# Optimization experiments

Measured on AMD Instinct MI355X. Metric: run time of the kernel, lower is better.

## Reference

```python
"""One inference step of a 4-layer hybrid autoregressive decoder trunk (YOCO-style dual path).

Layers 0..N_A-1 : HGRN2 gated linear recurrence with state expansion + SwiGLU FFN.
Layers N_A..DEPTH-1 : multi-head latent attention (DeepSeek-V3 style, decoupled rotary key) + SwiGLU FFN.
The compressed latent c_kv, the rotary key and the key/value up-projection are computed ONCE from
the residual stream after the last HGRN2 layer (including its FFN) and shared by every MLA layer;
each MLA layer owns its query-side projections and output projection.
Every sub-layer uses sandwich RMSNorm: x <- x + post_norm(f(pre_norm(x))).

Inputs:
  x_prompt        (BATCH, SEQ, D_MODEL)        new sequences, positions 0..SEQ-1
  x_sample        (DEC_BATCH, DEC_SEQ, D_MODEL) new tokens at positions PAST_LEN..PAST_LEN+DEC_SEQ-1
  state_hgrn      (N_A, DEC_BATCH, H_A, DK_A, DV_A)  recurrent state of each HGRN2 layer
  cache_kv_latent (N_POOL, PAGE_SIZE, KV_LORA)  paged, RMS-normalised latent c_kv (shared by all MLA layers)
  cache_k_rope    (N_POOL, PAGE_SIZE, ROPE_DIM) paged, rotated decoupled key (shared by all MLA layers)
  page_table      (DEC_BATCH, N_PAGES) int32    logical page -> physical page
  followed by the weights.
Output tuple:
  y_prompt          (BATCH, SEQ, D_MODEL)
  y_sample          (DEC_BATCH, DEC_SEQ, D_MODEL)
  state_hgrn_prompt (N_A, BATCH, H_A, DK_A, DV_A)      final HGRN2 states of the prompt group
  kv_latent_prompt  (BATCH, SEQ, KV_LORA)              latent rows written by the prompt group
  k_rope_prompt     (BATCH, SEQ, ROPE_DIM)             rotary key rows written by the prompt group
  state_hgrn_sample (N_A, DEC_BATCH, H_A, DK_A, DV_A)  updated HGRN2 states of the sample group
  kv_latent_sample  (DEC_BATCH, DEC_SEQ, KV_LORA)      new latent rows of the sample group
  k_rope_sample     (DEC_BATCH, DEC_SEQ, ROPE_DIM)     new rotary key rows of the sample group
"""
import math
import jax
import jax.numpy as jnp
from jax import lax

D_MODEL = 1024
BATCH = 8
SEQ = 2048
DEPTH = 4
DEC_BATCH = 128
DEC_SEQ = 1
PAST_LEN = 8192
PAGE_SIZE = 128

N_A = DEPTH // 2
N_B = DEPTH - N_A
D_A = D_MODEL
DK_A = 128
H_A = D_A // DK_A
DV_A = D_A // H_A
CHUNK_A = 32
LB_FLOOR = 1e-30
H_B = D_MODEL // 128
NOPE = 128
ROPE_DIM = 64
V_DIM = 128
Q_LORA = 384
KV_LORA = 256
ROPE_THETA = 10000.0
Q_BLOCK = 128
SCALE = (NOPE + ROPE_DIM) ** -0.5
MASK_VALUE = -1e30
D_FF = ((8 * D_MODEL // 3 + 255) // 256) * 256
EPS = 1e-6


def rmsnorm(x, gain):
    xf = x.astype(jnp.float32)
    y = xf * lax.rsqrt(jnp.mean(xf * xf, axis=-1, keepdims=True) + EPS)
    return (y * gain.astype(jnp.float32)).astype(x.dtype)


def rope(x, pos):
    half = x.shape[-1] // 2
    inv = ROPE_THETA ** (-jnp.arange(half, dtype=jnp.float32) / half)
    ang = pos.astype(jnp.float32)[:, None] * inv[None, :]
    shape = (1, x.shape[1]) + (1,) * (x.ndim - 3) + (half,)
    cos = jnp.cos(ang).reshape(shape)
    sin = jnp.sin(ang).reshape(shape)
    xf = x.astype(jnp.float32)
    x1, x2 = xf[..., :half], xf[..., half:]
    return jnp.concatenate([x1 * cos - x2 * sin, x2 * cos + x1 * sin], axis=-1).astype(x.dtype)


def swiglu(h, w_in, w_out):
    g, u = jnp.split(h @ w_in, 2, axis=-1)
    return (jax.nn.silu(g) * u) @ w_out


def hgrn_lower_bounds(lb_logits):
    p = jax.nn.softmax(lb_logits.astype(jnp.float32), axis=0)
    return jnp.cumsum(p, axis=0) - p[0:1]


def hgrn2_chunked(q, k, v, log_f, s0, chunk):
    '''S_t = diag(f_t) S_{t-1} + k_t v_t^T,  o_t = S_t^T q_t (token reads its own update).
    Chunkwise evaluation with exact per-token causality.
    q, k, log_f: (B, T, H, DK); v: (B, T, H, DV); s0: (B, H, DK, DV).'''
    B, T, H, _ = q.shape
    DV = v.shape[-1]
    n = T // chunk

    def to_chunks(a):
        return a.reshape(B, n, chunk, H, a.shape[-1]).transpose(1, 0, 3, 2, 4)

    tril = jnp.tril(jnp.ones((chunk, chunk), dtype=bool))

    def step(s, inp):
        qc, kc, vc, gc = inp
        b = jnp.cumsum(gc, axis=2)
        diff = b[:, :, :, None, :] - b[:, :, None, :, :]
        decay = jnp.where(tril[:, :, None], jnp.exp(jnp.minimum(diff, 0.0)), 0.0)
        scores = jnp.einsum('bhtk,bhsk,bhtsk->bhts', qc, kc, decay)
        o = (jnp.einsum('bhts,bhsv->bhtv', scores, vc)
             + jnp.einsum('bhtk,bhkv->bhtv', qc * jnp.exp(b), s))
        b_last = b[:, :, -1:, :]
        s = (jnp.exp(b_last[:, :, 0, :, None]) * s
             + jnp.einsum('bhsk,bhsv->bhkv', kc * jnp.exp(b_last - b), vc))
        return s, o

    s, o = lax.scan(step, s0, (to_chunks(q), to_chunks(k), to_chunks(v), to_chunks(log_f)))
    o = o.transpose(1, 0, 3, 2, 4).reshape(B, T, H, DV)
    return o, s


def hgrn2_mixer(h, s0, lb, w_in, g_norm, w_out):
    B, T, _ = h.shape
    q, fz, i, gz = jnp.split(h @ w_in, 4, axis=-1)

    def heads(a):
        return a.astype(jnp.float32).reshape(B, T, H_A, -1)

    q = jax.nn.silu(heads(q)) * (DK_A ** -0.5)
    lbh = lb.reshape(H_A, DK_A)
    log_lb = jnp.log(jnp.maximum(lbh, LB_FLOOR))
    log_f = jnp.logaddexp(log_lb, jnp.log1p(-lbh) + jax.nn.log_sigmoid(heads(fz)))
    log_f = jnp.minimum(log_f, 0.0)
    k = -jnp.expm1(log_f)
    v = heads(i)
    o, s = hgrn2_chunked(q, k, v, log_f, s0.astype(jnp.float32), math.gcd(T, CHUNK_A))
    o = o * lax.rsqrt(jnp.mean(o * o, axis=-1, keepdims=True) + EPS)
    o = o * g_norm.astype(jnp.float32).reshape(H_A, DV_A) * jax.nn.silu(heads(gz))
    return o.reshape(B, T, D_A).astype(h.dtype) @ w_out, s


def mla_shared_kv(x, pos, kv_norm, w_dkv, kv_a_norm):
    ckr = rmsnorm(x, kv_norm) @ w_dkv
    c = rmsnorm(ckr[..., :KV_LORA], kv_a_norm)
    kr = rope(ckr[..., KV_LORA:], pos)
    return c, kr


def mla_attend(q_lat, q_rope, c_all, kr_all, q_pos, k_pos):
    '''Absorbed MLA attention. q_lat (B,T,H,KV_LORA), q_rope (B,T,H,ROPE_DIM),
    c_all (B,S,KV_LORA), kr_all (B,S,ROPE_DIM). Returns latent outputs (B,T,H,KV_LORA).'''
    B, T = q_lat.shape[0], q_lat.shape[1]

    def block(qb):
        ql, qr, qp = qb
        s = (jnp.einsum('bthc,bsc->bhts', ql, c_all)
             + jnp.einsum('bthr,bsr->bhts', qr, kr_all)).astype(jnp.float32) * SCALE
        s = jnp.where(k_pos[None, None, None, :] <= qp[None, None, :, None], s, MASK_VALUE)
        p = jax.nn.softmax(s, axis=-1).astype(c_all.dtype)
        return jnp.einsum('bhts,bsc->bthc', p, c_all)

    if T > Q_BLOCK and T % Q_BLOCK == 0:
        nb = T // Q_BLOCK

        def split(a):
            return a.reshape((B, nb, Q_BLOCK) + a.shape[2:]).swapaxes(0, 1)

        out = lax.map(block, (split(q_lat), split(q_rope), q_pos.reshape(nb, Q_BLOCK)))
        return out.swapaxes(0, 1).reshape(B, T, H_B, KV_LORA)
    return block((q_lat, q_rope, q_pos))


def mla_mixer(h, pos, c_all, kr_all, k_pos, w_ukv, w_dq, q_a_norm, w_uq, w_out):
    B, T, _ = h.shape
    q = (rmsnorm(h @ w_dq, q_a_norm) @ w_uq).reshape(B, T, H_B, NOPE + ROPE_DIM)
    q_nope, q_rope = q[..., :NOPE], rope(q[..., NOPE:], pos)
    w_ukv_h = w_ukv.reshape(KV_LORA, H_B, NOPE + V_DIM)
    q_lat = jnp.einsum('bthn,chn->bthc', q_nope, w_ukv_h[..., :NOPE])
    o_lat = mla_attend(q_lat, q_rope, c_all, kr_all, pos, k_pos)
    o = jnp.einsum('bthc,chv->bthv', o_lat, w_ukv_h[..., NOPE:]).reshape(B, T, H_B * V_DIM)
    return o @ w_out


def run_trunk(x, hgrn_states, c_past, kr_past, pos,
              norm_gains, w_ffn_in, w_ffn_out, w_in_a, lb_logits, g_norm_a, w_out_a,
              kv_norm, w_dkv, kv_a_norm, w_ukv, w_dq, q_a_norm, w_uq, w_out_b):
    lb = hgrn_lower_bounds(lb_logits)
    new_states = []
    c_new = kr_new = c_all = kr_all = k_pos = None
    for l in range(DEPTH):
        g = norm_gains[l]
        h = rmsnorm(x, g[0])
        if l < N_A:
            mix, s = hgrn2_mixer(h, hgrn_states[l], lb[l], w_in_a[l], g_norm_a[l], w_out_a[l])
            new_states.append(s)
        else:
            if l == N_A:
                c_new, kr_new = mla_shared_kv(x, pos, kv_norm, w_dkv, kv_a_norm)
                if c_past is None:
                    c_all, kr_all, k_pos = c_new, kr_new, pos
                else:
                    past_len = c_past.shape[1]
                    c_all = jnp.concatenate([c_past.astype(c_new.dtype), c_new], axis=1)
                    kr_all = jnp.concatenate([kr_past.astype(kr_new.dtype), kr_new], axis=1)
                    k_pos = jnp.concatenate([jnp.arange(past_len, dtype=jnp.int32), pos])
            j = l - N_A
            mix = mla_mixer(h, pos, c_all, kr_all, k_pos, w_ukv, w_dq[j], q_a_norm[j], w_uq[j], w_out_b[j])
        x = x + rmsnorm(mix, g[1])
        x = x + rmsnorm(swiglu(rmsnorm(x, g[2]), w_ffn_in[l], w_ffn_out[l]), g[3])
    return x, jnp.stack(new_states), c_new, kr_new


def setup_inputs(seed: int = 0) -> dict:
    key = jax.random.key(seed)
    ks = jax.random.split(key, 24)
    f32 = jnp.float32

    def nrm(k, shape, fan_in):
        return jax.random.normal(k, shape, f32) * (fan_in ** -0.5)

    def gain(k, shape):
        return 1.0 + 0.05 * jax.random.normal(k, shape, f32)

    n_pages = PAST_LEN // PAGE_SIZE
    n_used = DEC_BATCH * n_pages
    n_pool = n_used + max(1, n_used // 4)
    page_table = jax.random.permutation(ks[5], n_pool)[:n_used].reshape(DEC_BATCH, n_pages).astype(jnp.int32)

    return {
        'x_prompt': jax.random.normal(ks[0], (BATCH, SEQ, D_MODEL), f32),
        'x_sample': jax.random.normal(ks[1], (DEC_BATCH, DEC_SEQ, D_MODEL), f32),
        'state_hgrn': 0.3 * jax.random.normal(ks[2], (N_A, DEC_BATCH, H_A, DK_A, DV_A), f32),
        'cache_kv_latent': jax.random.normal(ks[3], (n_pool, PAGE_SIZE, KV_LORA), f32),
        'cache_k_rope': jax.random.normal(ks[4], (n_pool, PAGE_SIZE, ROPE_DIM), f32),
        'page_table': page_table,
        'norm_gains': gain(ks[6], (DEPTH, 4, D_MODEL)),
        'w_ffn_in': nrm(ks[7], (DEPTH, D_MODEL, 2 * D_FF), D_MODEL),
        'w_ffn_out': nrm(ks[8], (DEPTH, D_FF, D_MODEL), D_FF),
        'w_in_a': nrm(ks[9], (N_A, D_MODEL, 4 * D_A), D_MODEL),
        'lb_logits': 0.5 * jax.random.normal(ks[10], (N_A, D_A), f32),
        'g_norm_a': gain(ks[11], (N_A, D_A)),
        'w_out_a': nrm(ks[12], (N_A, D_A, D_MODEL), D_A),
        'kv_norm': gain(ks[13], (D_MODEL,)),
        'w_dkv': nrm(ks[14], (D_MODEL, KV_LORA + ROPE_DIM), D_MODEL),
        'kv_a_norm': gain(ks[15], (KV_LORA,)),
        'w_ukv': nrm(ks[16], (KV_LORA, H_B * (NOPE + V_DIM)), KV_LORA),
        'w_dq': nrm(ks[17], (N_B, D_MODEL, Q_LORA), D_MODEL),
        'q_a_norm': gain(ks[18], (N_B, Q_LORA)),
        'w_uq': nrm(ks[19], (N_B, Q_LORA, H_B * (NOPE + ROPE_DIM)), Q_LORA),
        'w_out_b': nrm(ks[20], (N_B, H_B * V_DIM, D_MODEL), H_B * V_DIM),
    }


def reference(x_prompt, x_sample, state_hgrn, cache_kv_latent, cache_k_rope, page_table,
              norm_gains, w_ffn_in, w_ffn_out, w_in_a, lb_logits, g_norm_a, w_out_a,
              kv_norm, w_dkv, kv_a_norm, w_ukv, w_dq, q_a_norm, w_uq, w_out_b):
    weights = (norm_gains, w_ffn_in, w_ffn_out, w_in_a, lb_logits, g_norm_a, w_out_a,
               kv_norm, w_dkv, kv_a_norm, w_ukv, w_dq, q_a_norm, w_uq, w_out_b)
    pos_p = jnp.arange(x_prompt.shape[1], dtype=jnp.int32)
    s0_p = jnp.zeros((N_A, x_prompt.shape[0], H_A, DK_A, DV_A), jnp.float32)
    y_p, st_p, c_p, kr_p = run_trunk(x_prompt, s0_p, None, None, pos_p, *weights)
    db, n_pages = page_table.shape
    past_len = n_pages * cache_kv_latent.shape[1]
    c_past = cache_kv_latent[page_table].reshape(db, past_len, KV_LORA)
    kr_past = cache_k_rope[page_table].reshape(db, past_len, ROPE_DIM)
    pos_s = past_len + jnp.arange(x_sample.shape[1], dtype=jnp.int32)
    y_s, st_s, c_s, kr_s = run_trunk(x_sample, state_hgrn, c_past, kr_past, pos_s, *weights)
    return (y_p, y_s, st_p, c_p, kr_p, st_s, c_s, kr_s)
```

## Files before the change

### kernel.hip

```cpp
#include <hip/hip_runtime.h>
#include <cstdio>
#include <cstdint>
#include <math.h>
#define GAS __attribute__((address_space(1)))
#define LAS __attribute__((address_space(3)))
typedef unsigned short bf16;
typedef unsigned v4u __attribute__((ext_vector_type(4)));
typedef unsigned v2u __attribute__((ext_vector_type(2)));
typedef float f32x4 __attribute__((ext_vector_type(4)));
typedef short bf16x8 __attribute__((ext_vector_type(8)));
constexpr int NWAVES = 8, NTHR = 512;
constexpr int D = 1024, BATCH = 8, SEQ = 2048, MP = BATCH * SEQ, DB = 128, M = MP + DB;
constexpr int HA = 8, DK = 128, DV = 128;
constexpr int QL = 384, KVL = 256;
constexpr int PAST = 8192, PAGE = 128, NPAGES = PAST / PAGE;
constexpr int DFF = 2816;
constexpr float EPS = 1e-6f;
constexpr float QSCALE = 0.07216878364870322f * 1.4426950408889634f;
constexpr int QCP = 768;
constexpr int SCP = PAST + 64;

constexpr size_t MiB = 1u << 20;
constexpr size_t WS_CTL = 0, CTL_BYTES = 1 * MiB;
constexpr size_t WS_WIN   = 1 * MiB;
constexpr size_t WS_WOUTA = WS_WIN + 2 * (size_t)4096 * 1024 * 2;
constexpr size_t WS_WFIN  = WS_WOUTA + 2 * (size_t)1024 * 1024 * 2;
constexpr size_t WS_WFOUT = WS_WFIN + 4 * (size_t)5632 * 1024 * 2;
constexpr size_t WS_WDQ0  = WS_WFOUT + 4 * (size_t)1024 * 2816 * 2;
constexpr size_t WS_WDQ1  = WS_WDQ0 + (size_t)768 * 1024 * 2;
constexpr size_t WS_WUQ   = WS_WDQ1 + (size_t)512 * 1024 * 2;
constexpr size_t WS_WUKV  = WS_WUQ + 2 * (size_t)1536 * 384 * 2;
constexpr size_t WS_WUKVN = WS_WUKV + (size_t)2048 * 256 * 2;
constexpr size_t WS_WOUTB = WS_WUKVN + (size_t)256 * 2048 * 2;
constexpr size_t WS_CS    = WS_WOUTB + 2 * (size_t)1024 * 1024 * 2;
constexpr size_t WS_LBT   = WS_CS + (size_t)2049 * 64 * 4 + 256;
constexpr size_t WS_HN    = ((WS_LBT + 2 * 1024 * 2 * 4 + 4095) / 4096) * 4096;
constexpr size_t WS_QB    = WS_HN + (size_t)M * 1024 * 2;
constexpr size_t WS_VB    = WS_QB + (size_t)M * 1024 * 2;
constexpr size_t WS_GATE  = WS_VB + (size_t)M * 1024 * 2;
constexpr size_t WS_GB    = WS_GATE + (size_t)M * 1024 * 2;
constexpr size_t WS_OG    = WS_GB + (size_t)M * 1024 * 4;
constexpr size_t WS_MIX   = WS_OG + (size_t)M * 1024 * 2;
constexpr size_t WS_ACT   = WS_MIX + (size_t)M * 1024 * 4;
constexpr size_t WS_QC    = WS_ACT + (size_t)M * 2816 * 2;
constexpr size_t WS_QAN   = WS_QC + (size_t)M * QCP * 4;
constexpr size_t WS_CB    = WS_QAN + (size_t)M * 384 * 2;
constexpr size_t WS_KRB   = WS_CB + (size_t)M * 256 * 2;
constexpr size_t WS_QN    = WS_KRB + (size_t)MP * 64 * 2;
constexpr size_t WS_QR    = WS_QN + (size_t)M * 1024 * 2;
constexpr size_t WS_KN    = WS_QR + (size_t)M * 512 * 2;
constexpr size_t WS_VV    = WS_KN + (size_t)MP * 1024 * 2;
constexpr size_t WS_SC    = WS_VV + (size_t)MP * 1024 * 2;
constexpr size_t WS_PART  = WS_SC + (size_t)DB * 8 * SCP * 4;
constexpr size_t WS_PML   = WS_PART + (size_t)DB * 2 * 8 * 256 * 4;
constexpr size_t WS_QLAT  = WS_PML + (size_t)DB * 2 * 8 * 2 * 4;
constexpr size_t WS_END   = WS_QLAT + (size_t)DB * 8 * 320 * 4;
constexpr int CW_BAR = 4096;
constexpr int RING_BYTES = 131072, MISC_OFF = RING_BYTES + 320, LDS_BYTES = 147456;

__device__ __forceinline__ float bf2f(unsigned b) { return __uint_as_float(b << 16); }
__device__ __forceinline__ unsigned f2bf(float f) { unsigned u = __float_as_uint(f); return (u + 0x7fffu + ((u >> 16) & 1u)) >> 16; }
__device__ __forceinline__ unsigned pk2(float lo, float hi) { return f2bf(lo) | (f2bf(hi) << 16); }
typedef __bf16 bf16x2_t __attribute__((ext_vector_type(2)));
typedef float f32x2_t __attribute__((ext_vector_type(2)));
__device__ __forceinline__ unsigned cvtpk(float lo, float hi) { const f32x2_t v = {lo, hi}; const bf16x2_t b = __builtin_convertvector(v, bf16x2_t); return __builtin_bit_cast(unsigned, b); }
#define LDS_WAIT() asm volatile("s_waitcnt lgkmcnt(0)" ::: "memory")
__device__ __forceinline__ int lane_id_v() { int l; asm volatile("v_mbcnt_lo_u32_b32 %0, -1, 0\n\tv_mbcnt_hi_u32_b32 %0, -1, %0" : "=v"(l)); return l; }
__device__ __forceinline__ float shx(float v, int mask, int lane) { return __int_as_float(__builtin_amdgcn_ds_bpermute((lane ^ mask) << 2, __float_as_int(v))); }
__device__ __forceinline__ float wave_sum(float v) {
    const int lane = lane_id_v();
#pragma unroll
    for (int o = 1; o < 64; o <<= 1) v += shx(v, o, lane);
    return v;
}
__device__ __forceinline__ float wave_max(float v) {
    const int lane = lane_id_v();
#pragma unroll
    for (int o = 1; o < 64; o <<= 1) v = fmaxf(v, shx(v, o, lane));
    return v;
}
namespace pg8 {
#define PG8_LAS __attribute__((address_space(3)))
typedef unsigned short bf16_t;
typedef short bf16x8 __attribute__((ext_vector_type(8)));
typedef float f32x4 __attribute__((ext_vector_type(4)));
typedef unsigned u32x4 __attribute__((ext_vector_type(4)));
constexpr int BM = 256, BK = 64, HALF = 128, HTB = HALF * BK * 2  , STAGE_BYTES = 8 * HTB, NXCD = 8, WGM = 8;

__host__ __device__ __forceinline__ int lds_byte(int r, int c) { const int st = (r >> 4) * 2 + (c >> 5), rr = r & 15, cc = c & 31, ob = rr * 64 + cc * 2; return st * 1024 + (ob ^ (((ob >> 9) & 1) << 5)); }
__host__ __device__ __forceinline__ void stage_rc(int b, int& R, int& C) { const int st = b / 1024, sb = b % 1024, swz = sb ^ (((sb >> 9) & 1) << 5); R = (st >> 1) * 16 + swz / 64; C = (st & 1) * 32 + (swz % 64) / 2; }
__host__ __device__ __forceinline__ int perm32(int rho) { const int n = rho >> 4, i = rho & 15; return 8 * (i >> 2) + 4 * n + (i & 3); }

struct Unit { int pm, pn; };
struct Gemm { const bf16_t* A; const bf16_t* Bt; int M, N, K; };

struct StaticOrder {
    int nM, nN, nwg, G, c;
    __host__ __device__ void init(int M, int N, int G_, int c_) { nM = M / BM; nN = N / BM; nwg = nM * nN; G = G_; c = c_; }
    __host__ __device__ bool next(int i, Unit& u) const {
        const long L = (long)i * G + c; if (L >= nwg) return false;
        int wgid = (int)L; { const int q = nwg / NXCD, r = nwg % NXCD, xcd = wgid % NXCD, off = wgid / NXCD; wgid = (xcd < r ? xcd * (q + 1) : r * (q + 1) + (xcd - r) * q) + off; }
        const int nig = WGM * nN, gid = wgid / nig, fm = gid * WGM, gsz = (nM - fm) < WGM ? (nM - fm) : WGM;
        u.pm = fm + ((wgid % nig) % gsz); u.pn = (wgid % nig) / gsz; return true;
    }
    __device__ __forceinline__ void a_ready(const Unit&) const {}
    __device__ __forceinline__ void done(const Unit&) const {}
};

__device__ __forceinline__ unsigned cvt_pk_bf16(float lo, float hi) { unsigned r; asm volatile("v_cvt_pk_bf16_f32 %0, %1, %2" : "=v"(r) : "v"(lo), "v"(hi)); return r; }
typedef float f32x2 __attribute__((ext_vector_type(2)));
__device__ __forceinline__ float silu_fast(float x) { return x * __builtin_amdgcn_rcpf(1.0f + __expf(-x)); }
__device__ __forceinline__ float logf_gate(float z, float log_lb, float l1p) {
    const float lsig = fminf(z, 0.f) - __logf(1.0f + __expf(-fabsf(z)));
    const float bb = l1p + lsig;
    const float mx = fmaxf(log_lb, bb), mn = fminf(log_lb, bb);
    return fminf(mx + __logf(1.0f + __expf(mn - mx)), 0.f);
}
struct EpiF32 {
    static constexpr bool PERM = false, AFTER_DRAIN = false;
    float* C; int ldc;
    __device__ __forceinline__ void operator()(const f32x4 (&acc)[2][2][4][2], const Unit& u, int wr, int wc, int fr_, int fq_) const {
        const int ln_ = lane_id_v(); const int fr = ln_ & 15, fq = ln_ >> 4;
        const int row0 = u.pm * BM + wr * 64 + fr, col0 = u.pn * BM + wc * 32 + 4 * fq;
#pragma unroll
        for (int ai = 0; ai < 2; ++ai)
#pragma unroll
            for (int m = 0; m < 4; ++m) { float* rowp = C + (size_t)(row0 + ai * HALF + m * 16) * ldc + col0;
#pragma unroll
                for (int bj = 0; bj < 2; ++bj)
#pragma unroll
                    for (int n = 0; n < 2; ++n) *(f32x4*)(rowp + bj * HALF + n * 16) = acc[ai][bj][m][n]; }
    }
};
struct EpiBf16Split {
    static constexpr bool PERM = true, AFTER_DRAIN = false;
    bf16_t* O; int ldc; int split_cols; size_t split_stride;
    __device__ __forceinline__ void operator()(const f32x4 (&acc)[2][2][4][2], const Unit& u, int wr, int wc, int fr_, int fq_) const {
        const int ln_ = lane_id_v(); const int fr = ln_ & 15, fq = ln_ >> 4;
        const int row0 = u.pm * BM + wr * 64 + fr; int colt = u.pn * BM; bf16_t* base = O;
        if (split_cols) { const int t = colt / split_cols; base += (size_t)t * split_stride; colt -= t * split_cols; }
        const int col0 = colt + wc * 32 + 8 * fq;
#pragma unroll
        for (int ai = 0; ai < 2; ++ai)
#pragma unroll
            for (int m = 0; m < 4; ++m) { bf16_t* rowp = base + (size_t)(row0 + ai * HALF + m * 16) * ldc + col0;
#pragma unroll
                for (int bj = 0; bj < 2; ++bj) { const f32x4 v0 = acc[ai][bj][m][0], v1 = acc[ai][bj][m][1];
                    u32x4 w; w.x = cvt_pk_bf16(v0[0], v0[1]); w.y = cvt_pk_bf16(v0[2], v0[3]); w.z = cvt_pk_bf16(v1[0], v1[1]); w.w = cvt_pk_bf16(v1[2], v1[3]);
                    *(u32x4*)(rowp + bj * HALF) = w; } }
    }
};
struct EpiHgrnIn {
    static constexpr bool PERM = true, AFTER_DRAIN = false;
    unsigned char* ws; int layer;
    __device__ __forceinline__ void operator()(const f32x4 (&acc)[2][2][4][2], const Unit& u, int wr, int wc, int fr_, int fq_) const {
        const int ln_ = lane_id_v(); const int fr = ln_ & 15, fq = ln_ >> 4;
        const int row0 = u.pm * BM + wr * 64 + fr; const int type = u.pn >> 2; const int cl0 = (u.pn & 3) * 256 + wc * 32 + 8 * fq;
        if (type == 1) {
            const float* lbt = (const float*)(ws + WS_LBT) + (size_t)layer * 2048; float* GB = (float*)(ws + WS_GB);
#pragma unroll
            for (int bj = 0; bj < 2; ++bj) {
                const int cl = cl0 + bj * HALF;
                f32x4 t0 = *(const f32x4*)(lbt + 2 * cl), t1 = *(const f32x4*)(lbt + 2 * cl + 4), t2 = *(const f32x4*)(lbt + 2 * cl + 8), t3 = *(const f32x4*)(lbt + 2 * cl + 12);
#pragma unroll
                for (int ai = 0; ai < 2; ++ai)
#pragma unroll
                    for (int m = 0; m < 4; ++m) {
                        const f32x4 v0 = acc[ai][bj][m][0], v1 = acc[ai][bj][m][1]; f32x4 o0, o1;
                        o0[0] = logf_gate(v0[0], t0[0], t0[1]); o0[1] = logf_gate(v0[1], t0[2], t0[3]); o0[2] = logf_gate(v0[2], t1[0], t1[1]); o0[3] = logf_gate(v0[3], t1[2], t1[3]);
                        o1[0] = logf_gate(v1[0], t2[0], t2[1]); o1[1] = logf_gate(v1[1], t2[2], t2[3]); o1[2] = logf_gate(v1[2], t3[0], t3[1]); o1[3] = logf_gate(v1[3], t3[2], t3[3]);
                        float* p = GB + (size_t)(row0 + ai * HALF + m * 16) * 1024 + cl;
                        *(f32x4*)p = o0; *(f32x4*)(p + 4) = o1;
                    }
            }
        } else {
            bf16_t* dst = (bf16_t*)(ws + (type == 0 ? WS_QB : (type == 2 ? WS_VB : WS_GATE)));
#pragma unroll
            for (int ai = 0; ai < 2; ++ai)
#pragma unroll
                for (int m = 0; m < 4; ++m)
#pragma unroll
                    for (int bj = 0; bj < 2; ++bj) {
                        f32x4 v0 = acc[ai][bj][m][0], v1 = acc[ai][bj][m][1];
                        if (type == 0) {
#pragma unroll
                            for (int j = 0; j < 4; ++j) { v0[j] = silu_fast(v0[j]) * 0.08838834764831845f; v1[j] = silu_fast(v1[j]) * 0.08838834764831845f; }
                        } else if (type == 3) {
#pragma unroll
                            for (int j = 0; j < 4; ++j) { v0[j] = silu_fast(v0[j]); v1[j] = silu_fast(v1[j]); }
                        }
                        u32x4 w; w.x = cvt_pk_bf16(v0[0], v0[1]); w.y = cvt_pk_bf16(v0[2], v0[3]); w.z = cvt_pk_bf16(v1[0], v1[1]); w.w = cvt_pk_bf16(v1[2], v1[3]);
                        *(u32x4*)(dst + (size_t)(row0 + ai * HALF + m * 16) * 1024 + cl0 + bj * HALF) = w;
                    }
        }
    }
};
struct EpiSwiglu {
    static constexpr bool PERM = true, AFTER_DRAIN = false;
    bf16_t* ACT; int ldc;
    __device__ __forceinline__ void operator()(const f32x4 (&acc)[2][2][4][2], const Unit& u, int wr, int wc, int fr_, int fq_) const {
        const int ln_ = lane_id_v(); const int fr = ln_ & 15, fq = ln_ >> 4;
        const int row0 = u.pm * BM + wr * 64 + fr, col0 = u.pn * HALF + wc * 32 + 8 * fq;
#pragma unroll
        for (int ai = 0; ai < 2; ++ai)
#pragma unroll
            for (int m = 0; m < 4; ++m) {
                f32x4 r0, r1;
#pragma unroll
                for (int j = 0; j < 4; ++j) { r0[j] = silu_fast(acc[ai][0][m][0][j]) * acc[ai][1][m][0][j]; r1[j] = silu_fast(acc[ai][0][m][1][j]) * acc[ai][1][m][1][j]; }
                u32x4 w; w.x = cvt_pk_bf16(r0[0], r0[1]); w.y = cvt_pk_bf16(r0[2], r0[3]); w.z = cvt_pk_bf16(r1[0], r1[1]); w.w = cvt_pk_bf16(r1[2], r1[3]);
                *(u32x4*)(ACT + (size_t)(row0 + ai * HALF + m * 16) * ldc + col0) = w;
            }
    }
};
struct EpiRope {
    static constexpr bool PERM = true, AFTER_DRAIN = false;
    unsigned char* ws;
    __device__ __forceinline__ void operator()(const f32x4 (&acc)[2][2][4][2], const Unit& u, int wr, int wc, int fr_, int fq_) const {
        const int ln_ = lane_id_v(); const int fr = ln_ & 15, fq = ln_ >> 4;
        const int row0 = u.pm * BM + wr * 64 + fr;
        {
            bf16_t* QR = (bf16_t*)(ws + WS_QR); const float* CS = (const float*)(ws + WS_CS);
            const int rc0 = u.pn * BM + wc * 32 + 8 * fq;
#pragma unroll
            for (int ai = 0; ai < 2; ++ai)
#pragma unroll
                for (int m = 0; m < 4; ++m) { const int row = row0 + ai * HALF + m * 16; const int pos = row & 2047;
#pragma unroll
                    for (int bj = 0; bj < 2; ++bj) { const int rc = rc0 + bj * HALF; const int i0 = (rc & 63) >> 1;
                        const float* cp = CS + (size_t)(pos * 32 + i0) * 2;
                        u32x4 w;
                        { const f32x4 cc = *(const f32x4*)cp; const f32x4 v0 = acc[ai][bj][m][0];
                          w.x = cvt_pk_bf16(v0[0] * cc[0] - v0[1] * cc[1], v0[1] * cc[0] + v0[0] * cc[1]);
                          w.y = cvt_pk_bf16(v0[2] * cc[2] - v0[3] * cc[3], v0[3] * cc[2] + v0[2] * cc[3]); }
                        asm volatile("" ::: "memory");
                        { const f32x4 cc = *(const f32x4*)(cp + 4); const f32x4 v1 = acc[ai][bj][m][1];
                          w.z = cvt_pk_bf16(v1[0] * cc[0] - v1[1] * cc[1], v1[1] * cc[0] + v1[0] * cc[1]);
                          w.w = cvt_pk_bf16(v1[2] * cc[2] - v1[3] * cc[3], v1[3] * cc[2] + v1[2] * cc[3]); }
                        *(u32x4*)(QR + (size_t)row * 512 + rc) = w;
                        asm volatile("" ::: "memory"); } }
        }
    }
};
template <class Epi, class Sched, bool ALIGN_EPI = false, bool SP2 = false>
__device__ __forceinline__ void gemm_phase(PG8_LAS unsigned char* lds, const Gemm g, const Sched& S, const Epi& E, const int tid_in) {
    int tid_o = tid_in; asm volatile("" : "+v"(tid_o));
    const int tid = tid_o, wid = __builtin_amdgcn_readfirstlane(tid >> 6), lane = tid & 63, wr = wid >> 2, wc = wid & 3, fr = lane & 15, fq = lane >> 4;
    const int K = g.K, nt = K / BK;
    unsigned voffA[2], voffB[2];
#pragma unroll
    for (int i = 0; i < 2; ++i) { int R, C; stage_rc(tid * 16 + i * 8192, R, C); const int Rb = Epi::PERM ? ((R & ~31) + perm32(R & 31)) : R;
        voffA[i] = (unsigned)(R * K + C) * 2u; voffB[i] = (unsigned)(Rb * K + C) * 2u; }
    const size_t kstep = (size_t)(BK * 2);
    const size_t hstep = (size_t)HALF * K * 2;
    const size_t tstep = 2 * hstep;
    const unsigned ldsw = (unsigned)wid * 1024u;
    const int aoff = lds_byte(wr * 64 + fr, fq * 8), boff = lds_byte(wc * 32 + fr, fq * 8);
#define PG8_SA(b, h) (((b) * 2 + (h)) * HTB)
#define PG8_SB(b, h) ((4 + (b) * 2 + (h)) * HTB)
#define PG8_STAGE(bufoff, gbase, voff) do { _Pragma("unroll") for (int _i = 0; _i < 2; ++_i) \
        __builtin_amdgcn_global_load_lds((const unsigned*)((const char*)(gbase) + (voff)[_i]), (PG8_LAS unsigned*)(lds + (bufoff) + ldsw + _i * 8192), 16, 0, 0); } while (0)
#define PG8_LDA(dst, b, h) do { _Pragma("unroll") for (int m = 0; m < 4; ++m) _Pragma("unroll") for (int k = 0; k < 2; ++k) dst[m][k] = *(const PG8_LAS bf16x8*)(lds + PG8_SA(b, h) + aoff + m * 2048 + k * 1024); } while (0)
#define PG8_LDB(dst, b, h) do { _Pragma("unroll") for (int n = 0; n < 2; ++n) _Pragma("unroll") for (int k = 0; k < 2; ++k) dst[n][k] = *(const PG8_LAS bf16x8*)(lds + PG8_SB(b, h) + boff + n * 2048 + k * 1024); } while (0)
#define PG8_MMA(ai, bj, At, Bt) do { __builtin_amdgcn_s_setprio(1); _Pragma("unroll") for (int m = 0; m < 4; ++m) _Pragma("unroll") for (int n = 0; n < 2; ++n) _Pragma("unroll") for (int k = 0; k < 2; ++k) \
        acc[ai][bj][m][n] = __builtin_amdgcn_mfma_f32_16x16x32_bf16(Bt[n][k], At[m][k], acc[ai][bj][m][n], 0, 0, 0); __builtin_amdgcn_s_setprio(0); } while (0)
#define PG8_WAIT_V(n) asm volatile("s_waitcnt vmcnt(" #n ")" ::: "memory")
#define PG8_WAIT_L(n) asm volatile("s_waitcnt lgkmcnt(" #n ")" ::: "memory")
#define PG8_BAR __builtin_amdgcn_s_barrier()
#define PG8_SCHED __builtin_amdgcn_sched_barrier(0)
    Unit cur, nxt; int ui = 0;
    if (!S.next(0, cur)) return;
    f32x4 acc[2][2][4][2];
#pragma unroll
    for (int a = 0; a < 2; ++a)
#pragma unroll
        for (int b = 0; b < 2; ++b)
#pragma unroll
            for (int m = 0; m < 4; ++m)
#pragma unroll
                for (int n = 0; n < 2; ++n) acc[a][b][m][n] = (f32x4){0.f, 0.f, 0.f, 0.f};
    bf16x8 At[4][2], B0[2][2], B1[2][2];
    const char* cA = (const char*)g.A + (size_t)cur.pm * tstep; const char* cB = (const char*)g.Bt + (size_t)cur.pn * tstep;
    S.a_ready(cur);
    if constexpr (SP2) {
        PG8_STAGE(PG8_SB(0, 0), cB, voffB); PG8_STAGE(PG8_SB(0, 1), cB + hstep, voffB); PG8_STAGE(PG8_SA(0, 0), cA, voffA); PG8_STAGE(PG8_SA(0, 1), cA + hstep, voffA);
        if (wr == 1) PG8_BAR;
        PG8_WAIT_V(2); PG8_BAR;
        PG8_STAGE(PG8_SB(1, 0), cB + kstep, voffB); PG8_STAGE(PG8_SA(1, 0), cA + kstep, voffA); PG8_STAGE(PG8_SB(1, 1), cB + hstep + kstep, voffB);
        PG8_WAIT_V(6); PG8_BAR;
    } else {
        PG8_STAGE(PG8_SB(0, 0), cB, voffB); PG8_STAGE(PG8_SA(0, 0), cA, voffA); PG8_STAGE(PG8_SB(0, 1), cB + hstep, voffB); PG8_STAGE(PG8_SA(0, 1), cA + hstep, voffA);
        if (wr == 1) PG8_BAR;
        PG8_WAIT_V(4); PG8_BAR;
        PG8_STAGE(PG8_SB(1, 0), cB + kstep, voffB); PG8_STAGE(PG8_SA(1, 0), cA + kstep, voffA); PG8_STAGE(PG8_SB(1, 1), cB + hstep + kstep, voffB);
        PG8_WAIT_V(6); PG8_BAR;
    }
    for (;;) {
        const bool has_next = S.next(ui + 1, nxt);
        const char* nA = has_next ? (const char*)g.A + (size_t)nxt.pm * tstep : cA; const char* nB = has_next ? (const char*)g.Bt + (size_t)nxt.pn * tstep : cB;
        for (int t = 0; t < nt; t += 2) {
            const bool last = (t == nt - 2);
            const char* a1 = cA + (size_t)(t + 1) * kstep;
            const char* a2 = last ? nA : cA + (size_t)(t + 2) * kstep; const char* b2 = last ? nB : cB + (size_t)(t + 2) * kstep;
            const char* a3 = a2 + kstep; const char* b3 = b2 + kstep;
            if (last && has_next) S.a_ready(nxt);
            if constexpr (SP2) {
            PG8_LDB(B0, 0, 0); PG8_LDB(B1, 0, 1); PG8_SCHED; PG8_LDA(At, 0, 0); PG8_STAGE(PG8_SA(1, 1), a1 + hstep, voffA);
            PG8_WAIT_V(8); PG8_WAIT_L(0); PG8_BAR; PG8_MMA(0, 0, At, B0); PG8_MMA(0, 1, At, B1); PG8_BAR; PG8_SCHED;
            PG8_LDA(At, 0, 1); PG8_STAGE(PG8_SB(0, 0), b2, voffB); PG8_STAGE(PG8_SB(0, 1), b2 + hstep, voffB); PG8_STAGE(PG8_SA(0, 0), a2, voffA);
            PG8_WAIT_V(8); PG8_WAIT_L(0); PG8_BAR; PG8_MMA(1, 0, At, B0); PG8_MMA(1, 1, At, B1); PG8_BAR; PG8_SCHED;
            PG8_LDB(B0, 1, 0); PG8_LDB(B1, 1, 1); PG8_SCHED; PG8_LDA(At, 1, 0); PG8_STAGE(PG8_SA(0, 1), a2 + hstep, voffA);
            PG8_WAIT_V(8); PG8_WAIT_L(0); PG8_BAR; PG8_MMA(0, 0, At, B0); PG8_MMA(0, 1, At, B1); PG8_BAR; PG8_SCHED;
            PG8_LDA(At, 1, 1); PG8_STAGE(PG8_SB(1, 0), b3, voffB); PG8_STAGE(PG8_SB(1, 1), b3 + hstep, voffB); PG8_STAGE(PG8_SA(1, 0), a3, voffA);
            PG8_WAIT_V(8); PG8_WAIT_L(0); PG8_BAR; PG8_MMA(1, 0, At, B0); PG8_MMA(1, 1, At, B1); PG8_BAR; PG8_SCHED;
            } else {
            PG8_LDB(B0, 0, 0); PG8_SCHED; PG8_LDA(At, 0, 0); PG8_STAGE(PG8_SA(1, 1), a1 + hstep, voffA);
            PG8_WAIT_L(8); PG8_BAR; PG8_WAIT_L(0); PG8_MMA(0, 0, At, B0); PG8_BAR; PG8_SCHED;
            PG8_LDB(B1, 0, 1); PG8_STAGE(PG8_SB(0, 0), b2, voffB);
            PG8_BAR; PG8_WAIT_L(0); PG8_MMA(0, 1, At, B1); PG8_BAR;
            PG8_LDA(At, 0, 1); PG8_STAGE(PG8_SA(0, 0), a2, voffA);
            PG8_BAR; PG8_WAIT_L(0); PG8_MMA(1, 0, At, B0); PG8_BAR; PG8_SCHED;
            PG8_STAGE(PG8_SB(0, 1), b2 + hstep, voffB);
            PG8_WAIT_V(6); PG8_BAR; PG8_MMA(1, 1, At, B1); PG8_BAR;
            PG8_LDB(B0, 1, 0); PG8_SCHED; PG8_LDA(At, 1, 0); PG8_STAGE(PG8_SA(0, 1), a2 + hstep, voffA);
            PG8_WAIT_L(8); PG8_BAR; PG8_WAIT_L(0); PG8_MMA(0, 0, At, B0); PG8_BAR; PG8_SCHED;
            PG8_LDB(B1, 1, 1); PG8_STAGE(PG8_SB(1, 0), b3, voffB);
            PG8_BAR; PG8_WAIT_L(0); PG8_MMA(0, 1, At, B1); PG8_BAR;
            PG8_LDA(At, 1, 1); PG8_STAGE(PG8_SA(1, 0), a3, voffA);
            PG8_BAR; PG8_WAIT_L(0); PG8_MMA(1, 0, At, B0); PG8_BAR; PG8_SCHED;
            PG8_STAGE(PG8_SB(1, 1), b3 + hstep, voffB);
            PG8_WAIT_V(6); PG8_BAR; PG8_MMA(1, 1, At, B1); PG8_BAR;
            }
        }
        if constexpr (ALIGN_EPI) { if (wr == 0) PG8_BAR; }
        if constexpr (!Epi::AFTER_DRAIN) { E(acc, cur, wr, wc, fr, fq); S.done(cur); }
        if (!has_next) break;
#pragma unroll
        for (int a = 0; a < 2; ++a)
#pragma unroll
            for (int b = 0; b < 2; ++b)
#pragma unroll
                for (int m = 0; m < 4; ++m)
#pragma unroll
                    for (int n = 0; n < 2; ++n) acc[a][b][m][n] = (f32x4){0.f, 0.f, 0.f, 0.f};
        cur = nxt; cA = nA; cB = nB; ++ui;
        if constexpr (ALIGN_EPI) { if (wr == 1) PG8_BAR; }
    }
    PG8_WAIT_V(0);
    if constexpr (!ALIGN_EPI) { if (wr == 0) PG8_BAR; }
    PG8_BAR;
    if constexpr (Epi::AFTER_DRAIN) { E.fused(acc, cur, wr, wc, fr, fq, lds, wid, lane); S.done(cur); }
#undef PG8_SA
#undef PG8_SB
#undef PG8_STAGE
#undef PG8_LDA
#undef PG8_LDB
#undef PG8_MMA
#undef PG8_WAIT_V
#undef PG8_WAIT_L
#undef PG8_BAR
#undef PG8_SCHED
}
}
#define XB_TMO      128
#define XB_XCNT(j)  (256  + 64 * (j))
#define XB_XSUB(j)  (1280 + 64 * (j))
#define XB_XGEN(j)  (2304 + 64 * (j))
#define XB_TOP      3328
#define XB_TOPGEN   3392
#define XCD_BAR_WORDS 3456
#define XB_SPIN_CAP (1u << 18)

__device__ __forceinline__ unsigned xb_ld(unsigned* p)              { return __hip_atomic_load(p, __ATOMIC_RELAXED, __HIP_MEMORY_SCOPE_AGENT); }
__device__ __forceinline__ unsigned xb_add(unsigned* p, unsigned v) { return __hip_atomic_fetch_add(p, v, __ATOMIC_RELAXED, __HIP_MEMORY_SCOPE_AGENT); }
__device__ __forceinline__ unsigned xb_xcc_id() { return (unsigned)__builtin_amdgcn_s_getreg((3 << 11) | 20) & 0xFu; }
#define XB_SPIN(cond, bar) do { unsigned _sp = 0; while (cond) { __builtin_amdgcn_s_sleep(1); \
    if ((++_sp & 255u) == 0u) { if (xb_ld(&(bar)[XB_TMO])) break; if (_sp > XB_SPIN_CAP) { atomicAdd(&(bar)[XB_TMO], 1u); break; } } } } while (0)

struct XcdBarrier {
    int wave; unsigned* bar; unsigned x;
    volatile LAS unsigned* st;
};

__device__ __forceinline__ bool xb_thread0(int wave) { return wave == 0 && lane_id_v() == 0; }
__device__ __forceinline__ XcdBarrier xcd_barrier_post(unsigned* bar, volatile LAS unsigned* st, int wave) {
    XcdBarrier b; b.wave = wave; b.bar = bar; b.x = xb_xcc_id(); b.st = st;
    if (xb_thread0(wave)) (void)xb_add(&bar[XB_XCNT(b.x)], 1u);
    return b;
}
__device__ __forceinline__ void xcd_barrier_complete(unsigned* bar, unsigned x, unsigned& nloc, unsigned& nx) {
    const unsigned G = gridDim.x * gridDim.y * gridDim.z;
    unsigned sum, cnt, mine, sp = 0u;
    for (;;) {
        sum = 0u; cnt = 0u; mine = 0u;
#pragma unroll
        for (unsigned j = 0; j < 16; ++j) { const unsigned c = xb_ld(&bar[XB_XCNT(j)]); sum += c; cnt += (c > 0u) ? 1u : 0u; mine = (j == x) ? c : mine; }
        if (sum == G) break;
        __builtin_amdgcn_s_sleep(1);
        if ((++sp & 255u) == 0u) { if (xb_ld(&bar[XB_TMO])) break; if (sp > XB_SPIN_CAP) { atomicAdd(&bar[XB_TMO], 1u); break; } }
    }
    nloc = mine > 0u ? mine : 1u; nx = cnt > 0u ? cnt : 1u;
}

__device__ __forceinline__ void xcd_barrier(const XcdBarrier& b) {
    asm volatile("s_waitcnt vmcnt(0)" ::: "memory");
    __syncthreads();
    if (xb_thread0(b.wave)) {
        unsigned* bar = b.bar; asm volatile("" : "+s"(bar));
        __builtin_amdgcn_s_waitcnt(0);
        unsigned nloc = b.st[0], nx = b.st[1];
        if (nloc == 0u) { unsigned xo = b.x; asm volatile("" : "+s"(xo)); xcd_barrier_complete(bar, xo, nloc, nx); b.st[0] = nloc; b.st[1] = nx; }
        const unsigned old = xb_add(&bar[XB_XSUB(b.x)], 1u);
        const unsigned gen = old / nloc;
        if (old + 1u == (gen + 1u) * nloc) {
            __builtin_amdgcn_fence(__ATOMIC_RELEASE, "agent");
            asm volatile("s_waitcnt vmcnt(0)" ::: "memory");
            const unsigned og = xb_add(&bar[XB_TOP], 1u);
            const unsigned tg = og / nx;
            if (og + 1u == (tg + 1u) * nx) xb_add(&bar[XB_TOPGEN], 1u);
            else XB_SPIN(xb_ld(&bar[XB_TOPGEN]) == tg, bar);
            __builtin_amdgcn_fence(__ATOMIC_ACQUIRE, "agent");
            xb_add(&bar[XB_XGEN(b.x)], 1u);
            asm volatile("s_waitcnt vmcnt(0)" ::: "memory");
        } else {
            XB_SPIN(xb_ld(&bar[XB_XGEN(b.x)]) == gen, bar);
            __builtin_amdgcn_fence(__ATOMIC_ACQUIRE, "agent");
            asm volatile("s_waitcnt vmcnt(0)" ::: "memory");
        }
    }
    __syncthreads();
}
template <int NT> __device__ __forceinline__ void sg_tile(const bf16* A, int r0, const bf16* Bt, const int (&nrow)[NT], int K, int lane, f32x4 (&acc)[NT]) {
    const bf16* ap = A + (size_t)(r0 + (lane & 15)) * K + 8 * (lane >> 4);
    const bf16* bp[NT];
#pragma unroll
    for (int t = 0; t < NT; ++t) bp[t] = Bt + (size_t)(nrow[t] + (lane & 15)) * K + 8 * (lane >> 4);
#pragma unroll 4
    for (int k = 0; k < K; k += 32) {
        const bf16x8 av = *(const bf16x8*)(ap + k);
#pragma unroll
        for (int t = 0; t < NT; ++t) { const bf16x8 bv = *(const bf16x8*)(bp[t] + k); acc[t] = __builtin_amdgcn_mfma_f32_16x16x32_bf16(av, bv, acc[t], 0, 0, 0); }
    }
}
__device__ __forceinline__ void sg_hgrn_in(const bf16* HN, const bf16* Wt, bf16* QB, float* GB, bf16* VB, bf16* GATE, const float* lbt, int gw, int NGW, int lane) {
    const bf16* A = HN + (size_t)MP * 1024;
    for (int tile = gw; tile < 8 * 256; tile += NGW) {
        const int mt = tile & 7, nt = tile >> 3; const int nrow[1] = {nt * 16}; f32x4 acc[1] = {{0.f, 0.f, 0.f, 0.f}};
        sg_tile<1>(A, mt * 16, Wt, nrow, 1024, lane, acc);
        const int col = nt * 16 + (lane & 15), type = col >> 10, c = col & 1023;
        const float llb = lbt[2 * c], l1p = lbt[2 * c + 1];
#pragma unroll
        for (int reg = 0; reg < 4; ++reg) {
            const size_t o = (size_t)(MP + mt * 16 + 4 * (lane >> 4) + reg) * 1024 + c; const float x = acc[0][reg];
            if (type == 0) QB[o] = (bf16)f2bf(pg8::silu_fast(x) * 0.08838834764831845f);
            else if (type == 1) GB[o] = pg8::logf_gate(x, llb, l1p);
            else if (type == 2) VB[o] = (bf16)f2bf(x);
            else GATE[o] = (bf16)f2bf(pg8::silu_fast(x));
        }
    }
}
__device__ __forceinline__ void sg_f32(const bf16* Abuf, int K, const bf16* Wt, int N, float* C, int ldc, int gw, int NGW, int lane) {
    const bf16* A = Abuf + (size_t)MP * K;
    for (int tile = gw; tile < 8 * (N / 16); tile += NGW) {
        const int mt = tile & 7, nt = tile >> 3; const int nrow[1] = {nt * 16}; f32x4 acc[1] = {{0.f, 0.f, 0.f, 0.f}};
        sg_tile<1>(A, mt * 16, Wt, nrow, K, lane, acc);
#pragma unroll
        for (int reg = 0; reg < 4; ++reg) C[(size_t)(MP + mt * 16 + 4 * (lane >> 4) + reg) * ldc + nt * 16 + (lane & 15)] = acc[0][reg];
    }
}
__device__ __forceinline__ void sg_swiglu(const bf16* HN, const bf16* Wt, bf16* ACT, int gw, int NGW, int lane) {
    const bf16* A = HN + (size_t)MP * 1024;
    for (int tile = gw; tile < 8 * (DFF / 16); tile += NGW) {
        const int mt = tile & 7, nt = tile >> 3, j0 = nt * 16; const int ng = 256 * (j0 >> 7) + (j0 & 127); const int nrow[2] = {ng, ng + 128};
        f32x4 acc[2] = {{0.f, 0.f, 0.f, 0.f}, {0.f, 0.f, 0.f, 0.f}};
        sg_tile<2>(A, mt * 16, Wt, nrow, 1024, lane, acc);
#pragma unroll
        for (int reg = 0; reg < 4; ++reg) ACT[(size_t)(MP + mt * 16 + 4 * (lane >> 4) + reg) * DFF + j0 + (lane & 15)] = (bf16)f2bf(pg8::silu_fast(acc[0][reg]) * acc[1][reg]);
    }
}
__device__ __forceinline__ void sg_uq(const bf16* QAN, const bf16* Wt, bf16* QN, bf16* QR, const float* CS, int gw, int NGW, int lane) {
    const bf16* A = QAN + (size_t)MP * QL;
    for (int tile = gw; tile < 8 * (1536 / 16); tile += NGW) {
        const int mt = tile & 7, nt = tile >> 3; const int nrow[1] = {nt * 16}; f32x4 acc[1] = {{0.f, 0.f, 0.f, 0.f}};
        sg_tile<1>(A, mt * 16, Wt, nrow, QL, lane, acc);
        const int col = nt * 16 + (lane & 15);
#pragma unroll
        for (int reg = 0; reg < 4; ++reg) {
            const int row = MP + mt * 16 + 4 * (lane >> 4) + reg; const float x = acc[0][reg]; const float partner = shx(x, 1, lane);
            if (col < 1024) QN[(size_t)row * 1024 + col] = (bf16)f2bf(x);
            else { const int rc = col - 1024, h = rc >> 6, ii = rc & 63, i = ii >> 1; const float cs = CS[(size_t)(2048 * 32 + i) * 2], sn = CS[(size_t)(2048 * 32 + i) * 2 + 1];
                float o; int ref;
                if ((ii & 1) == 0) { o = x * cs - partner * sn; ref = i; } else { o = x * cs + partner * sn; ref = 32 + i; }
                QR[(size_t)row * 512 + h * 64 + ref] = (bf16)f2bf(o); }
        }
    }
}

__device__ __forceinline__ int maprow(int kind, int j) {
    if (kind == 1) { if (j < DFF) return 256 * (j >> 7) + (j & 127); const int jj = j - DFF; return 256 * (jj >> 7) + 128 + (jj & 127); }
    if (kind == 2) return 384 + j;
    if (kind == 3) { const int h = j / 192, n = j - h * 192; if (n < 128) return h * 128 + n; const int i = n - 128; return 1024 + h * 64 + (i < 32 ? 2 * i : 2 * (i - 32) + 1); }
    if (kind == 4) { const int h = j >> 8, n = j & 255; return n < 128 ? h * 128 + n : 1024 + h * 128 + (n - 128); }
    return j;
}
__device__ __forceinline__ void cvt_item(const float* W, int K, int N, bf16* WT, int kind, const float* gain, float scale, LAS float* scr, int item, int lane) {
    const int nblk = N / 32, kb = item / nblk, nb = item - kb * nblk, k0 = 64 * kb, n0 = 32 * nb;
#pragma unroll 8
    for (int i = 0; i < 32; ++i) { const int kk = 2 * i + (lane >> 5); const float g = gain ? gain[k0 + kk] * scale : scale;
        scr[kk * 33 + (lane & 31)] = W[(size_t)(k0 + kk) * N + n0 + (lane & 31)] * g; }
    LDS_WAIT(); asm volatile("" ::: "memory");
    const int c = lane & 7;
#pragma unroll
    for (int j = 0; j < 4; ++j) { const int n = (lane >> 3) + 8 * j; const LAS float* s = scr + (8 * c) * 33 + n;
        v4u o; o.x = pk2(s[0 * 33], s[1 * 33]); o.y = pk2(s[2 * 33], s[3 * 33]); o.z = pk2(s[4 * 33], s[5 * 33]); o.w = pk2(s[6 * 33], s[7 * 33]);
        *(v4u*)(WT + (size_t)maprow(kind, n0 + n) * K + k0 + 8 * c) = o; }
    LDS_WAIT(); asm volatile("" ::: "memory");
}
__device__ __forceinline__ void row_resid_norm(const float* mix, float* X, const float* gain, bf16* HN, int lane) {
    const f32x4* mr = (const f32x4*)mix + lane; f32x4* xr = (f32x4*)X + lane; const f32x4* gr = (const f32x4*)gain + lane;
    f32x4 v[4]; float s = 0.f;
#pragma unroll
    for (int j = 0; j < 4; ++j) { v[j] = mr[64 * j]; s += (v[j][0] * v[j][0] + v[j][1] * v[j][1]) + (v[j][2] * v[j][2] + v[j][3] * v[j][3]); }
    const float r = rsqrtf(wave_sum(s) * (1.f / 1024.f) + EPS); float s2 = 0.f;
#pragma unroll
    for (int j = 0; j < 4; ++j) { const f32x4 x = xr[64 * j] + v[j] * r * gr[64 * j]; xr[64 * j] = x; v[j] = x; s2 += (x[0] * x[0] + x[1] * x[1]) + (x[2] * x[2] + x[3] * x[3]); }
    const float r2 = rsqrtf(wave_sum(s2) * (1.f / 1024.f) + EPS);
    v2u* o8 = (v2u*)HN + lane;
#pragma unroll
    for (int j = 0; j < 4; ++j) { v2u w; w.x = pk2(v[j][0] * r2, v[j][1] * r2); w.y = pk2(v[j][2] * r2, v[j][3] * r2); o8[64 * j] = w; }
}
__device__ __forceinline__ void hgrn_naive_phase(const bf16* QB, const float* GB, const bf16* VB, const bf16* GATE, const float* gnorm, const float* s0, float* st_p, float* st_s, bf16* OG,
                                                 LAS unsigned char* lds, int wg, int G, int tid) {
    LAS float* sq = (LAS float*)lds; LAS float* sf = sq + 128; LAS float* sk = sf + 128; LAS float* red = sk + 128;
    const int dv = tid & 127; const bool active = tid < 128;
    for (int unit = wg; unit < 64 + DB * HA; unit += G) {
        const bool prompt = unit < 64; const int uu = prompt ? unit : unit - 64; const int seq = uu >> 3, h = uu & 7;
        const int T = prompt ? SEQ : 1; const int row0 = prompt ? seq * SEQ : MP + seq;
        const size_t sb = ((size_t)seq * HA + h) * DK * DV;
        float S[128];
#pragma unroll
        for (int k = 0; k < 128; ++k) S[k] = (!prompt && active) ? s0[sb + (size_t)k * DV + dv] : 0.f;
        for (int t = 0; t < T; ++t) {
            const size_t o = (size_t)(row0 + t) * 1024 + h * 128 + dv;
            __syncthreads();
            float v = 0.f;
            if (active) { sq[dv] = bf2f(QB[o]); const float lf = GB[o]; sf[dv] = expf(lf); sk[dv] = -expm1f(lf); v = bf2f(VB[o]); }
            __syncthreads();
            float ov = 0.f;
            if (active) {
#pragma unroll
                for (int k = 0; k < 128; ++k) { S[k] = sf[k] * S[k] + sk[k] * v; ov += sq[k] * S[k]; }
            }
            const float ss = wave_sum(ov * ov);
            if (active && (tid & 63) == 0) red[tid >> 6] = ss;
            __syncthreads();
            if (active) { const float r = rsqrtf((red[0] + red[1]) * (1.f / 128.f) + EPS); OG[o] = (bf16)f2bf(ov * r * gnorm[h * 128 + dv] * bf2f(GATE[o])); }
        }
        if (active) { float* so = (prompt ? st_p : st_s) + sb;
#pragma unroll
            for (int k = 0; k < 128; ++k) so[(size_t)k * DV + dv] = S[k]; }
    }
}
__device__ __forceinline__ void attn_naive_phase(const bf16* QN, const bf16* QR, const bf16* KN, const bf16* KRB, const bf16* VV, bf16* O, LAS unsigned char* lds, int wg, int G, int tid) {
    LAS float* sc = (LAS float*)lds;
    LAS float* red = sc + SEQ;
    LAS float* part = red + 16;
    const int g16 = tid >> 4, l16 = tid & 15, wave = tid >> 6;
    for (int unit = wg; unit < BATCH * 8 * SEQ; unit += G) {
        const int t = unit & (SEQ - 1), h = (unit >> 11) & 7, b = unit >> 14; const size_t row = (size_t)b * SEQ + t;
        const v4u qa = *(const v4u*)(QN + row * 1024 + h * 128 + 8 * l16); const v2u qb = *(const v2u*)(QR + row * 512 + h * 64 + 4 * l16);
        float qf[12];
        qf[0] = bf2f(qa.x & 0xffff); qf[1] = bf2f(qa.x >> 16); qf[2] = bf2f(qa.y & 0xffff); qf[3] = bf2f(qa.y >> 16); qf[4] = bf2f(qa.z & 0xffff); qf[5] = bf2f(qa.z >> 16); qf[6] = bf2f(qa.w & 0xffff); qf[7] = bf2f(qa.w >> 16);
        qf[8] = bf2f(qb.x & 0xffff); qf[9] = bf2f(qb.x >> 16); qf[10] = bf2f(qb.y & 0xffff); qf[11] = bf2f(qb.y >> 16);
        __syncthreads();
        float mx = -1e30f;
        for (int s = g16; s <= t; s += 32) {
            const size_t kr = (size_t)b * SEQ + s;
            const v4u ka = *(const v4u*)(KN + kr * 1024 + h * 128 + 8 * l16); const v2u kb = *(const v2u*)(KRB + kr * 64 + 4 * l16);
            float d = qf[0] * bf2f(ka.x & 0xffff) + qf[1] * bf2f(ka.x >> 16) + qf[2] * bf2f(ka.y & 0xffff) + qf[3] * bf2f(ka.y >> 16) + qf[4] * bf2f(ka.z & 0xffff) + qf[5] * bf2f(ka.z >> 16) + qf[6] * bf2f(ka.w & 0xffff) + qf[7] * bf2f(ka.w >> 16)
                    + qf[8] * bf2f(kb.x & 0xffff) + qf[9] * bf2f(kb.x >> 16) + qf[10] * bf2f(kb.y & 0xffff) + qf[11] * bf2f(kb.y >> 16);
            { const int ln = tid & 63; d += shx(d, 1, ln); d += shx(d, 2, ln); d += shx(d, 4, ln); d += shx(d, 8, ln); }
            if (l16 == 0) sc[s] = d;
            mx = fmaxf(mx, d);
        }
        mx = wave_max(mx);
        if ((tid & 63) == 0) red[wave] = mx;
        __syncthreads();
        mx = fmaxf(fmaxf(fmaxf(red[0], red[1]), fmaxf(red[2], red[3])), fmaxf(fmaxf(red[4], red[5]), fmaxf(red[6], red[7])));
        float sum = 0.f;
        for (int s = tid; s <= t; s += NTHR) { const float p = exp2f(sc[s] - mx); sc[s] = p; sum += p; }
        sum = wave_sum(sum);
        if ((tid & 63) == 0) red[8 + wave] = sum;
        __syncthreads();
        sum = ((red[8] + red[9]) + (red[10] + red[11])) + ((red[12] + red[13]) + (red[14] + red[15]));
        const int d = tid & 127, pt = tid >> 7;
        float o = 0.f;
        for (int s = pt; s <= t; s += 4) o += sc[s] * bf2f(VV[((size_t)b * SEQ + s) * 1024 + h * 128 + d]);
        part[pt * 128 + d] = o;
        __syncthreads();
        if (pt == 0) O[row * 1024 + h * 128 + d] = (bf16)f2bf(((part[d] + part[128 + d]) + (part[256 + d] + part[384 + d])) / sum);
    }
}
__device__ __forceinline__ void decode_naive_phase(const bf16* QN, const bf16* QR, const bf16* WUKVN, const bf16* WUKV, const float* cache_c, const float* cache_kr, const int* page_table,
                                                   const float* c_s, const float* kr_s, float* SC, bf16* O, LAS unsigned char* lds, int wg, int G, int tid) {
    LAS float* ql = (LAS float*)lds;
    LAS float* qr = ql + 8 * 256;
    LAS float* red = qr + 8 * 64;
    LAS float* smx = red + 64;
    LAS float* ssum = smx + 8;
    LAS float* part = ssum + 8;
    const int lane = tid & 63, wave = tid >> 6;
    for (int b = wg; b < DB; b += G) {
        const size_t row = (size_t)MP + b;
        __syncthreads();
        { const int c = tid & 255, hh = tid >> 8;
            for (int h = hh * 4; h < hh * 4 + 4; ++h) { float a = 0.f;
                for (int n = 0; n < 128; ++n) a += bf2f(QN[row * 1024 + h * 128 + n]) * bf2f(WUKVN[(size_t)c * 2048 + h * 256 + n]);
                ql[h * 256 + c] = a; } }
        qr[tid] = bf2f(QR[row * 512 + tid]);
        __syncthreads();
        float* sc = SC + (size_t)b * 8 * SCP;
        float mx[8];
#pragma unroll
        for (int h = 0; h < 8; ++h) mx[h] = -1e30f;
        for (int s = wave; s <= PAST; s += NWAVES) {
            const float* cp; const float* kp;
            if (s < PAST) { const int pg = page_table[b * NPAGES + (s >> 7)]; cp = cache_c + ((size_t)pg * PAGE + (s & 127)) * 256; kp = cache_kr + ((size_t)pg * PAGE + (s & 127)) * 64; }
            else { cp = c_s + (size_t)b * 256; kp = kr_s + (size_t)b * 64; }
            const f32x4 cv = *(const f32x4*)(cp + 4 * lane); const float kv = kp[lane];
#pragma unroll
            for (int h = 0; h < 8; ++h) {
                const f32x4 q4 = *(const LAS f32x4*)(ql + h * 256 + 4 * lane);
                float d = (q4[0] * cv[0] + q4[1] * cv[1]) + (q4[2] * cv[2] + q4[3] * cv[3]) + qr[h * 64 + lane] * kv;
                d = wave_sum(d);
                if (lane == 0) sc[(size_t)h * SCP + s] = d;
                mx[h] = fmaxf(mx[h], d);
            }
        }
#pragma unroll
        for (int h = 0; h < 8; ++h) if (lane == 0) red[h * 8 + wave] = mx[h];
        asm volatile("s_waitcnt vmcnt(0)" ::: "memory");
        __syncthreads();
        if (tid < 8) { float m = red[tid * 8]; for (int w = 1; w < 8; ++w) m = fmaxf(m, red[tid * 8 + w]); smx[tid] = m; }
        __syncthreads();
#pragma unroll
        for (int h = 0; h < 8; ++h) {
            float sum = 0.f; const float m = smx[h];
            for (int s = tid; s <= PAST; s += NTHR) { const float p = exp2f(sc[(size_t)h * SCP + s] - m); sc[(size_t)h * SCP + s] = p; sum += p; }
            sum = wave_sum(sum);
            if (lane == 0) red[h * 8 + wave] = sum;
        }
        asm volatile("s_waitcnt vmcnt(0)" ::: "memory");
        __syncthreads();
        if (tid < 8) { float m = 0.f; for (int w = 0; w < 8; ++w) m += red[tid * 8 + w]; ssum[tid] = m; }
        __syncthreads();
        { const int c = tid & 255, pt = tid >> 8;
            float a[8];
#pragma unroll
            for (int h = 0; h < 8; ++h) a[h] = 0.f;
            for (int s = pt; s <= PAST; s += 2) {
                float cv;
                if (s < PAST) { const int pg = page_table[b * NPAGES + (s >> 7)]; cv = cache_c[((size_t)pg * PAGE + (s & 127)) * 256 + c]; }
                else cv = c_s[(size_t)b * 256 + c];
#pragma unroll
                for (int h = 0; h < 8; ++h) a[h] += sc[(size_t)h * SCP + s] * cv;
            }
#pragma unroll
            for (int h = 0; h < 8; ++h) part[(pt * 8 + h) * 256 + c] = a[h];
        }
        __syncthreads();
        for (int i = tid; i < 8 * 256; i += NTHR) { const int h = i >> 8; ql[i] = (part[i] + part[8 * 256 + i]) / ssum[h]; }
        __syncthreads();
        for (int idx = tid; idx < 1024; idx += NTHR) {
            const int h = idx >> 7; const bf16* w = WUKV + (size_t)(1024 + idx) * 256; float a = 0.f;
            for (int c = 0; c < 256; ++c) a += ql[h * 256 + c] * bf2f(w[c]);
            O[row * 1024 + idx] = (bf16)f2bf(a);
        }
    }
}
typedef float f32x16 __attribute__((ext_vector_type(16)));
__device__ __forceinline__ void attn_prompt_phase(const bf16* QN, const bf16* QR, const bf16* KN, const bf16* KRB, const bf16* VT, bf16* O, LAS unsigned char* lds, int wg, int G, int tid) {
    constexpr int KP = 400, VP = 136, KTB = 64 * KP, VTB = 128 * VP, BUFB = KTB + VTB;
    const int lane = tid & 63, wave = __builtin_amdgcn_readfirstlane(tid >> 6), r32 = lane & 31, hh = lane >> 5;
    const int c0 = tid, c1 = tid + 512;
    for (int unit = wg; unit < 256; unit += G) {
        const int bh = unit >> 2, pr = unit & 3, b = bh >> 3, h = bh & 7;
        for (int half = 0; half < 2; ++half) {
            const int qb = half ? 7 - pr : pr; const int ntiles = 4 * (qb + 1); const int q0 = 256 * qb + 32 * wave;
            const size_t qrow = (size_t)b * SEQ + q0 + r32;
            bf16x8 Qf[12];
#pragma unroll
            for (int ks = 0; ks < 8; ++ks) Qf[ks] = *(const bf16x8*)(QN + qrow * 1024 + h * 128 + 16 * ks + 8 * hh);
#pragma unroll
            for (int ks = 0; ks < 4; ++ks) Qf[8 + ks] = *(const bf16x8*)(QR + qrow * 512 + h * 64 + 16 * ks + 8 * hh);
            f32x16 Oa[4];
#pragma unroll
            for (int nb = 0; nb < 4; ++nb)
#pragma unroll
                for (int i = 0; i < 16; ++i) Oa[nb][i] = 0.f;
            float m = -1e30f, l = 0.f;
            v4u sk0, sk1, skr, sv0, sv1;
#define ATT_LOAD(kt) do { const size_t key0 = (size_t)b * SEQ + 64 * (kt); \
                sk0 = *(const v4u*)(KN + (key0 + (c0 >> 4)) * 1024 + h * 128 + (c0 & 15) * 8); sk1 = *(const v4u*)(KN + (key0 + (c1 >> 4)) * 1024 + h * 128 + (c1 & 15) * 8); \
                skr = *(const v4u*)(KRB + (key0 + (tid >> 3)) * 64 + (tid & 7) * 8); \
                sv0 = *(const v4u*)(VT + (size_t)(h * 128 + (c0 >> 3)) * MP + key0 + (c0 & 7) * 8); sv1 = *(const v4u*)(VT + (size_t)(h * 128 + (c1 >> 3)) * MP + key0 + (c1 & 7) * 8); } while (0)
#define ATT_WRITE(bi) do { LAS unsigned char* base = lds + (bi) * BUFB; \
                *(LAS v4u*)(base + (c0 >> 4) * KP + (c0 & 15) * 16) = sk0; *(LAS v4u*)(base + (c1 >> 4) * KP + (c1 & 15) * 16) = sk1; *(LAS v4u*)(base + (tid >> 3) * KP + 256 + (tid & 7) * 16) = skr; \
                { LAS v2u* p = (LAS v2u*)(base + KTB + (c0 >> 3) * VP + (c0 & 7) * 16); p[0] = (v2u){sv0.x, sv0.y}; p[1] = (v2u){sv0.z, sv0.w}; } \
                { LAS v2u* p = (LAS v2u*)(base + KTB + (c1 >> 3) * VP + (c1 & 7) * 16); p[0] = (v2u){sv1.x, sv1.y}; p[1] = (v2u){sv1.z, sv1.w}; } } while (0)
            ATT_LOAD(0); ATT_WRITE(0);
            __syncthreads();
            for (int kt = 0; kt < ntiles; ++kt) {
                if (kt + 1 < ntiles) ATT_LOAD(kt + 1);
                if (64 * kt <= q0 + 31) {
                    const LAS unsigned char* kb_ = lds + (kt & 1) * BUFB; const LAS unsigned char* vb_ = kb_ + KTB;
                    for (int kb = 0; kb < 2; ++kb) {
                        if (64 * kt + 32 * kb > q0 + 31) break;
                        f32x16 X;
#pragma unroll
                        for (int i = 0; i < 16; ++i) X[i] = 0.f;
                        const LAS unsigned char* kp = kb_ + (32 * kb + r32) * KP + hh * 16;
#pragma unroll
                        for (int ks = 0; ks < 12; ++ks) {
                            const bf16x8 kf = *(const LAS bf16x8*)(kp + ks * 32);
                            X = __builtin_amdgcn_mfma_f32_32x32x16_bf16(kf, Qf[ks], X, 0, 0, 0);
                            if ((ks & 3) == 3) asm volatile("" ::: "memory");
                        }
                        if (64 * kt + 32 * kb + 31 > q0) {
                            const int qi = q0 + r32, kbase = 64 * kt + 32 * kb + 4 * hh;
#pragma unroll
                            for (int i = 0; i < 16; ++i) { const int kr = kbase + (i & 3) + 8 * (i >> 2); if (kr > qi) X[i] = -1e30f; }
                        }
                        float mx = X[0];
#pragma unroll
                        for (int i = 1; i < 16; ++i) mx = fmaxf(mx, X[i]);
                        mx = fmaxf(mx, shx(mx, 32, lane));
                        const float mn = fmaxf(m, mx), alpha = __builtin_amdgcn_exp2f(m - mn); m = mn;
                        float ls = 0.f;
#pragma unroll
                        for (int i = 0; i < 16; ++i) { X[i] = __builtin_amdgcn_exp2f(X[i] - mn); ls += X[i]; }
                        l = l * alpha + ls;
                        if (__any(alpha != 1.0f)) {
#pragma unroll
                            for (int nb = 0; nb < 4; ++nb)
#pragma unroll
                                for (int i = 0; i < 16; ++i) Oa[nb][i] *= alpha;
                        }
                        bf16x8 Pf[2];
#pragma unroll
                        for (int s = 0; s < 2; ++s) {
                            v4u w0;
                            w0.x = cvtpk(X[8 * s + 0], X[8 * s + 1]); w0.y = cvtpk(X[8 * s + 2], X[8 * s + 3]); w0.z = cvtpk(X[8 * s + 4], X[8 * s + 5]); w0.w = cvtpk(X[8 * s + 6], X[8 * s + 7]);
                            Pf[s] = __builtin_bit_cast(bf16x8, w0);
                        }
                        const LAS unsigned char* vp0 = vb_ + r32 * VP + (32 * kb + 4 * hh) * 2;
#pragma unroll
                        for (int nb = 0; nb < 4; ++nb) {
#pragma unroll
                            for (int s = 0; s < 2; ++s) {
                                const LAS unsigned char* vp = vp0 + 32 * nb * VP + 32 * s;
                                const v2u a0 = *(const LAS v2u*)vp, a1 = *(const LAS v2u*)(vp + 16);
                                const v4u av = (v4u){a0.x, a0.y, a1.x, a1.y};
                                Oa[nb] = __builtin_amdgcn_mfma_f32_32x32x16_bf16(__builtin_bit_cast(bf16x8, av), Pf[s], Oa[nb], 0, 0, 0);
                            }
                            if (nb & 1) asm volatile("" ::: "memory");
                        }
                    }
                }
                if (kt + 1 < ntiles) ATT_WRITE((kt + 1) & 1);
                __syncthreads();
            }
#undef ATT_LOAD
#undef ATT_WRITE
            l += shx(l, 32, lane);
            const float inv = 1.0f / l;
            bf16* orow = O + qrow * 1024 + h * 128;
#pragma unroll
            for (int nb = 0; nb < 4; ++nb)
#pragma unroll
                for (int g = 0; g < 4; ++g) {
                    v2u w; w.x = pk2(Oa[nb][4 * g + 0] * inv, Oa[nb][4 * g + 1] * inv); w.y = pk2(Oa[nb][4 * g + 2] * inv, Oa[nb][4 * g + 3] * inv);
                    *(v2u*)(orow + 32 * nb + 8 * g + 4 * hh) = w;
                }
        }
    }
}
typedef float f32x4v __attribute__((ext_vector_type(4)));
__device__ __forceinline__ void hgrn_phase(const bf16* QB, const float* GB, const bf16* VB, const bf16* GATE, const float* gnorm, const float* s0, float* st_p, float* st_s, bf16* OG,
                                           LAS unsigned char* lds, int wg, int G, int tid) {
    constexpr int QDP = 272, TP = 80;
    const int lane = tid & 63, wave = __builtin_amdgcn_readfirstlane(tid >> 6), l15 = lane & 15, q4 = lane >> 4;
    if (wg < 64) {
        LAS unsigned char* QD = lds; LAS unsigned char* KD = QD + 32 * QDP; LAS unsigned char* KLT = KD + 32 * QDP; LAS unsigned char* VTt = KLT + 128 * TP; LAS unsigned char* AM = VTt + 128 * TP;
        LAS float* Dv = (LAS float*)(AM + 32 * TP); LAS float* tot = Dv + 128; LAS float* ssq = tot + 512;
        const int kc = tid & 127, tg = tid >> 7;
        for (int unit = wg; unit < 64; unit += G) {
            const int b = unit >> 3, h = unit & 7; const size_t row0 = (size_t)b * SEQ;
            f32x4v S[8];
#pragma unroll
            for (int kt = 0; kt < 8; ++kt) S[kt] = (f32x4v){0.f, 0.f, 0.f, 0.f};
            const float gn = gnorm[h * 128 + 16 * wave + l15];
            float gr[8]; unsigned qr[8], vr[8];
#define HG_LOAD(c) do { _Pragma("unroll") for (int i = 0; i < 8; ++i) { const size_t o_ = (row0 + 32 * (c) + 8 * tg + i) * 1024 + h * 128 + kc; gr[i] = GB[o_]; qr[i] = QB[o_]; vr[i] = VB[o_]; } } while (0)
            HG_LOAD(0);
            for (int c = 0; c < SEQ / 32; ++c) {
                float p[8]; p[0] = gr[0];
#pragma unroll
                for (int i = 1; i < 8; ++i) p[i] = p[i - 1] + gr[i];
                tot[tg * 128 + kc] = p[7];
                __syncthreads();
                float off = 0.f, blast = 0.f;
#pragma unroll
                for (int j = 0; j < 4; ++j) { const float tv = tot[j * 128 + kc]; blast += tv; if (j < tg) off += tv; }
                float kl[8];
#pragma unroll
                for (int i = 0; i < 8; ++i) {
                    const float bc = off + p[i], e = __expf(bc), kk = -expm1f(gr[i]);
                    const float qd = bf2f(qr[i]) * e, kd = kk * __expf(-fmaxf(bc, -80.f)); kl[i] = kk * __expf(blast - bc);
                    *(LAS bf16*)(QD + (8 * tg + i) * QDP + kc * 2) = (bf16)f2bf(qd);
                    *(LAS bf16*)(KD + (8 * tg + i) * QDP + kc * 2) = (bf16)f2bf(kd);
                }
                *(LAS v4u*)(KLT + kc * TP + tg * 16) = (v4u){pk2(kl[0], kl[1]), pk2(kl[2], kl[3]), pk2(kl[4], kl[5]), pk2(kl[6], kl[7])};
                *(LAS v4u*)(VTt + kc * TP + tg * 16) = (v4u){vr[0] | (vr[1] << 16), vr[2] | (vr[3] << 16), vr[4] | (vr[5] << 16), vr[6] | (vr[7] << 16)};
                if (tg == 0) Dv[kc] = __expf(blast);
                __syncthreads();
                if (c + 1 < SEQ / 32) HG_LOAD(c + 1);
                unsigned gt[8];
#pragma unroll
                for (int i = 0; i < 8; ++i) gt[i] = GATE[(row0 + 32 * c + 16 * (i >> 2) + 4 * q4 + (i & 3)) * 1024 + h * 128 + 16 * wave + l15];
                if (wave < 4) {
                    const int ti = wave >> 1, si = wave & 1; f32x4v a = (f32x4v){0.f, 0.f, 0.f, 0.f};
                    if (si <= ti) {
#pragma unroll
                        for (int ks = 0; ks < 4; ++ks) {
                            const bf16x8 af = *(const LAS bf16x8*)(QD + (16 * ti + l15) * QDP + 64 * ks + 16 * q4), bfr = *(const LAS bf16x8*)(KD + (16 * si + l15) * QDP + 64 * ks + 16 * q4);
                            a = __builtin_amdgcn_mfma_f32_16x16x32_bf16(af, bfr, a, 0, 0, 0);
                        }
                    }
#pragma unroll
                    for (int r = 0; r < 4; ++r) { const int t = 16 * ti + 4 * q4 + r, s = 16 * si + l15; *(LAS bf16*)(AM + t * TP + s * 2) = (bf16)f2bf(s <= t ? a[r] : 0.f); }
                }
                __syncthreads();
                const bf16x8 vtf = *(const LAS bf16x8*)(VTt + (16 * wave + l15) * TP + 16 * q4);
                bf16x8 Sb[4];
#pragma unroll
                for (int ks = 0; ks < 4; ++ks) { const v4u w = (v4u){pk2(S[2 * ks][0], S[2 * ks][1]), pk2(S[2 * ks][2], S[2 * ks][3]), pk2(S[2 * ks + 1][0], S[2 * ks + 1][1]), pk2(S[2 * ks + 1][2], S[2 * ks + 1][3])}; Sb[ks] = __builtin_bit_cast(bf16x8, w); }
                f32x4v o[2];
#pragma unroll
                for (int tt = 0; tt < 2; ++tt) {
                    const bf16x8 amf = *(const LAS bf16x8*)(AM + (16 * tt + l15) * TP + 16 * q4);
                    o[tt] = __builtin_amdgcn_mfma_f32_16x16x32_bf16(amf, vtf, (f32x4v){0.f, 0.f, 0.f, 0.f}, 0, 0, 0);
#pragma unroll
                    for (int ks = 0; ks < 4; ++ks) {
                        const LAS unsigned char* qp = QD + (16 * tt + l15) * QDP + (32 * ks + 4 * q4) * 2;
                        const v2u a0 = *(const LAS v2u*)qp, a1 = *(const LAS v2u*)(qp + 32);
                        const v4u av = (v4u){a0.x, a0.y, a1.x, a1.y};
                        o[tt] = __builtin_amdgcn_mfma_f32_16x16x32_bf16(__builtin_bit_cast(bf16x8, av), Sb[ks], o[tt], 0, 0, 0);
                    }
                }
#pragma unroll
                for (int kt = 0; kt < 8; ++kt) {
                    const f32x4v d4 = *(const LAS f32x4v*)(Dv + 16 * kt + 4 * q4);
                    const bf16x8 klf = *(const LAS bf16x8*)(KLT + (16 * kt + l15) * TP + 16 * q4);
                    S[kt] = __builtin_amdgcn_mfma_f32_16x16x32_bf16(klf, vtf, S[kt] * d4, 0, 0, 0);
                }
#pragma unroll
                for (int tt = 0; tt < 2; ++tt)
#pragma unroll
                    for (int r = 0; r < 4; ++r) { float ss = o[tt][r] * o[tt][r]; ss += shx(ss, 1, lane); ss += shx(ss, 2, lane); ss += shx(ss, 4, lane); ss += shx(ss, 8, lane);
                        if (l15 == 0) ssq[(16 * tt + 4 * q4 + r) * 8 + wave] = ss; }
                __syncthreads();
#pragma unroll
                for (int tt = 0; tt < 2; ++tt)
#pragma unroll
                    for (int r = 0; r < 4; ++r) { const int t = 16 * tt + 4 * q4 + r;
                        const f32x4v s0v = *(const LAS f32x4v*)(ssq + t * 8), s1v = *(const LAS f32x4v*)(ssq + t * 8 + 4);
                        const float rs = rsqrtf(((s0v[0] + s0v[1]) + (s0v[2] + s0v[3]) + (s1v[0] + s1v[1]) + (s1v[2] + s1v[3])) * (1.f / 128.f) + EPS);
                        OG[(row0 + 32 * c + t) * 1024 + h * 128 + 16 * wave + l15] = (bf16)f2bf(o[tt][r] * rs * gn * bf2f(gt[4 * tt + r])); }
            }
#undef HG_LOAD
            float* so = st_p + ((size_t)b * HA + h) * DK * DV + 16 * wave + l15;
#pragma unroll
            for (int kt = 0; kt < 8; ++kt)
#pragma unroll
                for (int r = 0; r < 4; ++r) so[(size_t)(16 * kt + 4 * q4 + r) * DV] = S[kt][r];
            __syncthreads();
        }
    }
    if (G <= 64 || wg >= 64) {
        LAS float* sq = (LAS float*)lds; LAS float* sf = sq + 128; LAS float* skk = sf + 128; LAS float* sv = skk + 128; LAS float* red = sv + 128; LAS float* po = red + 16;
        const int first = G > 64 ? wg - 64 : wg, step = G > 64 ? G - 64 : G;
        for (int unit = first; unit < DB * HA; unit += step) {
            const int b = unit >> 3, h = unit & 7; const size_t idx = ((size_t)MP + b) * 1024 + h * 128 + (tid & 127); const size_t sb = ((size_t)b * HA + h) * DK * DV;
            __syncthreads();
            if (tid < 128) { sq[tid] = bf2f(QB[idx]); const float g = GB[idx]; sf[tid] = expf(g); skk[tid] = -expm1f(g); sv[tid] = bf2f(VB[idx]); }
            __syncthreads();
            const int dv4 = (tid & 31) * 4, kg = tid >> 5;
            const f32x4v vv = *(const LAS f32x4v*)(sv + dv4); f32x4v oacc = (f32x4v){0.f, 0.f, 0.f, 0.f};
#pragma unroll
            for (int i = 0; i < 8; ++i) { const int k = kg + 16 * i; const f32x4v s = *(const f32x4v*)(s0 + sb + (size_t)k * DV + dv4);
                const f32x4v sn = s * sf[k] + vv * skk[k]; *(f32x4v*)(st_s + sb + (size_t)k * DV + dv4) = sn; oacc += sn * sq[k]; }
            *(LAS f32x4v*)(po + kg * 128 + dv4) = oacc;
            __syncthreads();
            float ov = 0.f;
            if (tid < 128) {
#pragma unroll
                for (int j = 0; j < 16; ++j) ov += po[j * 128 + tid];
            }
            const float ss = wave_sum(ov * ov);
            if (tid < 128 && lane == 0) red[wave] = ss;
            __syncthreads();
            if (tid < 128) { const float rs = rsqrtf((red[0] + red[1]) * (1.f / 128.f) + EPS); OG[idx] = (bf16)f2bf(ov * rs * gnorm[h * 128 + tid] * bf2f(GATE[idx])); }
        }
    }
}
__device__ __forceinline__ void decode_phase(const bf16* QN, const bf16* QR, const bf16* WUKVN, const float* cache_c, const float* cache_kr, const int* page_table,
                                             float* PART, float* PML, float* QLAT, LAS unsigned char* lds, int wg, int G, int tid) {
    constexpr int QLP = 656;
    LAS unsigned char* QL = lds;
    LAS float* WO = (LAS float*)(lds + 16384);
    LAS float* WM = WO + 8 * 8 * 256;
    const int lane = tid & 63, wave = __builtin_amdgcn_readfirstlane(tid >> 6), l15 = lane & 15, q4 = lane >> 4;
    for (int unit = wg; unit < 2 * DB; unit += G) {
        const int b = unit >> 1, sp = unit & 1; const size_t row = (size_t)MP + b;
        __syncthreads();
        {
            const int c = tid & 255, hh = tid >> 8;
#pragma unroll 1
            for (int h = hh * 4; h < hh * 4 + 4; ++h) {
                const v4u* qp = (const v4u*)(QN + row * 1024 + h * 128); const v4u* wp = (const v4u*)(WUKVN + (size_t)c * 2048 + h * 256);
                float a = 0.f;
#pragma unroll 4
                for (int i = 0; i < 16; ++i) { const v4u qv = qp[i], wv = wp[i];
                    a += bf2f(qv.x & 0xffff) * bf2f(wv.x & 0xffff) + bf2f(qv.x >> 16) * bf2f(wv.x >> 16) + bf2f(qv.y & 0xffff) * bf2f(wv.y & 0xffff) + bf2f(qv.y >> 16) * bf2f(wv.y >> 16)
                       + bf2f(qv.z & 0xffff) * bf2f(wv.z & 0xffff) + bf2f(qv.z >> 16) * bf2f(wv.z >> 16) + bf2f(qv.w & 0xffff) * bf2f(wv.w & 0xffff) + bf2f(qv.w >> 16) * bf2f(wv.w >> 16); }
                *(LAS bf16*)(QL + h * QLP + c * 2) = (bf16)f2bf(a);
                if (sp == 0) QLAT[((size_t)b * 8 + h) * 320 + c] = a;
            }
            { const int h = tid >> 6, i = tid & 63; const unsigned qv = QR[row * 512 + tid]; *(LAS bf16*)(QL + h * QLP + 512 + i * 2) = (bf16)qv; if (sp == 0) QLAT[((size_t)b * 8 + h) * 320 + 256 + i] = bf2f(qv); }
            for (int i = tid; i < 8 * QLP / 4; i += NTHR) ((LAS unsigned*)(QL + 8 * QLP))[i] = 0u;
        }
        __syncthreads();
        bf16x8 ID[2];
        { v4u w0, w1; const int kl = 8 * q4;
#define IDW(x, j) ((kl + (j) == 16 * (x) + l15) ? 0x3F80u : 0u)
            w0.x = IDW(0, 0) | (IDW(0, 1) << 16); w0.y = IDW(0, 2) | (IDW(0, 3) << 16); w0.z = IDW(0, 4) | (IDW(0, 5) << 16); w0.w = IDW(0, 6) | (IDW(0, 7) << 16);
            w1.x = IDW(1, 0) | (IDW(1, 1) << 16); w1.y = IDW(1, 2) | (IDW(1, 3) << 16); w1.z = IDW(1, 4) | (IDW(1, 5) << 16); w1.w = IDW(1, 6) | (IDW(1, 7) << 16);
#undef IDW
            ID[0] = __builtin_bit_cast(bf16x8, w0); ID[1] = __builtin_bit_cast(bf16x8, w1); }
        f32x4v Oa[16];
#pragma unroll
        for (int cb = 0; cb < 16; ++cb) Oa[cb] = (f32x4v){0.f, 0.f, 0.f, 0.f};
        float m = -1e30f, l = 0.f;
        const LAS unsigned char* qfp = QL + l15 * QLP + 16 * q4;
        for (int pi = 0; pi < 4; ++pi) {
            const int page = page_table[b * NPAGES + 32 * sp + 4 * wave + pi];
            for (int st = 0; st < 8; ++st) {
                const size_t slot = (size_t)page * PAGE + 16 * st + l15;
                const GAS float* crow = (const GAS float*)cache_c + slot * 256 + 8 * q4; const GAS float* krow = (const GAS float*)cache_kr + slot * 64 + 8 * q4;
                f32x4v raw[20];
#pragma unroll
                for (int ks = 0; ks < 10; ++ks) {
                    const GAS float* p = ks < 8 ? crow + 32 * ks : krow + 32 * (ks - 8);
                    raw[2 * ks] = __builtin_nontemporal_load((const GAS f32x4v*)p); raw[2 * ks + 1] = __builtin_nontemporal_load((const GAS f32x4v*)(p + 4));
                }
                bf16x8 Cf[10];
#pragma unroll
                for (int ks = 0; ks < 10; ++ks) {
                    const f32x4v r0 = raw[2 * ks], r1 = raw[2 * ks + 1];
                    const v4u w = (v4u){cvtpk(r0[0], r0[1]), cvtpk(r0[2], r0[3]), cvtpk(r1[0], r1[1]), cvtpk(r1[2], r1[3])};
                    Cf[ks] = __builtin_bit_cast(bf16x8, w);
                }
                f32x4v S = (f32x4v){0.f, 0.f, 0.f, 0.f};
#pragma unroll
                for (int ks = 0; ks < 10; ++ks) { const bf16x8 qf = *(const LAS bf16x8*)(qfp + 64 * ks); S = __builtin_amdgcn_mfma_f32_16x16x32_bf16(Cf[ks], qf, S, 0, 0, 0); }
                float mx = fmaxf(fmaxf(S[0], S[1]), fmaxf(S[2], S[3]));
                mx = fmaxf(mx, shx(mx, 16, lane)); mx = fmaxf(mx, shx(mx, 32, lane));
                const float mn = fmaxf(m, mx), alpha = __builtin_amdgcn_exp2f(m - mn); m = mn;
                const float p0 = __builtin_amdgcn_exp2f(S[0] - mn), p1 = __builtin_amdgcn_exp2f(S[1] - mn), p2 = __builtin_amdgcn_exp2f(S[2] - mn), p3 = __builtin_amdgcn_exp2f(S[3] - mn);
                l = l * alpha + ((p0 + p1) + (p2 + p3));
                if (__any(alpha != 1.0f)) {
#pragma unroll
                    for (int cb = 0; cb < 16; ++cb) Oa[cb] *= alpha;
                }
                const v4u pw = (v4u){cvtpk(p0, p1), cvtpk(p2, p3), 0u, 0u};
                const bf16x8 Pf = __builtin_bit_cast(bf16x8, pw);
#pragma unroll
                for (int cb = 0; cb < 16; ++cb) {
                    const f32x4v Dt = __builtin_amdgcn_mfma_f32_16x16x32_bf16(Cf[cb >> 1], ID[cb & 1], (f32x4v){0.f, 0.f, 0.f, 0.f}, 0, 0, 0);
                    const v4u aw = (v4u){cvtpk(Dt[0], Dt[1]), cvtpk(Dt[2], Dt[3]), 0u, 0u};
                    Oa[cb] = __builtin_amdgcn_mfma_f32_16x16x32_bf16(__builtin_bit_cast(bf16x8, aw), Pf, Oa[cb], 0, 0, 0);
                }
            }
        }
        l += shx(l, 16, lane); l += shx(l, 32, lane);
        if (l15 < 8) {
#pragma unroll
            for (int cb = 0; cb < 16; ++cb) *(LAS f32x4v*)(WO + (wave * 8 + l15) * 256 + 16 * cb + 4 * q4) = Oa[cb];
            if (q4 == 0) { WM[(wave * 8 + l15) * 2] = m; WM[(wave * 8 + l15) * 2 + 1] = l; }
        }
        __syncthreads();
        {
            const int t2 = wave * 64 + lane_id_v(); const int h = t2 >> 6, ch4 = (t2 & 63) * 4;
            float M = -1e30f;
#pragma unroll
            for (int w = 0; w < 8; ++w) M = fmaxf(M, WM[(w * 8 + h) * 2]);
            float L = 0.f; f32x4v acc = (f32x4v){0.f, 0.f, 0.f, 0.f};
#pragma unroll
            for (int w = 0; w < 8; ++w) { const float e = __builtin_amdgcn_exp2f(WM[(w * 8 + h) * 2] - M); L += WM[(w * 8 + h) * 2 + 1] * e; acc += *(const LAS f32x4v*)(WO + (w * 8 + h) * 256 + ch4) * e; }
            *(f32x4v*)(PART + (((size_t)b * 2 + sp) * 8 + h) * 256 + ch4) = acc;
            if ((t2 & 63) == 0) { PML[(((size_t)b * 2 + sp) * 8 + h) * 2] = M; PML[(((size_t)b * 2 + sp) * 8 + h) * 2 + 1] = L; }
        }
    }
}
__device__ __forceinline__ void decode_combine_phase(const float* PART, const float* PML, const float* QLAT, const float* c_s, const float* kr_s, const bf16* WUKV, bf16* O, LAS unsigned char* lds, int wg, int G, int tid) {
    LAS float* ol = (LAS float*)lds;
    LAS float* sn = ol + 8 * 256;
    const int lane = tid & 63, wave = __builtin_amdgcn_readfirstlane(tid >> 6);
    for (int b = wg; b < DB; b += G) {
        __syncthreads();
        { const float* q = QLAT + ((size_t)b * 8 + wave) * 320; float d = 0.f;
#pragma unroll
            for (int i = 0; i < 4; ++i) d += q[lane + 64 * i] * c_s[(size_t)b * 256 + lane + 64 * i];
            d += q[256 + lane] * kr_s[(size_t)b * 64 + lane];
            d = wave_sum(d);
            if (lane == 0) sn[wave] = d; }
        __syncthreads();
        { const int h = tid >> 6, ch4 = (tid & 63) * 4;
            const float m0 = PML[(((size_t)b * 2 + 0) * 8 + h) * 2], l0 = PML[(((size_t)b * 2 + 0) * 8 + h) * 2 + 1], m1 = PML[(((size_t)b * 2 + 1) * 8 + h) * 2], l1 = PML[(((size_t)b * 2 + 1) * 8 + h) * 2 + 1], s2 = sn[h];
            const float Mx = fmaxf(fmaxf(m0, m1), s2), w0 = __builtin_amdgcn_exp2f(m0 - Mx), w1 = __builtin_amdgcn_exp2f(m1 - Mx), w2 = __builtin_amdgcn_exp2f(s2 - Mx);
            const float invL = 1.0f / (l0 * w0 + l1 * w1 + w2);
            const f32x4v a0 = *(const f32x4v*)(PART + (((size_t)b * 2 + 0) * 8 + h) * 256 + ch4), a1 = *(const f32x4v*)(PART + (((size_t)b * 2 + 1) * 8 + h) * 256 + ch4), cn = *(const f32x4v*)(c_s + (size_t)b * 256 + ch4);
            *(LAS f32x4v*)(ol + h * 256 + ch4) = (a0 * w0 + a1 * w1 + cn * w2) * invL; }
        __syncthreads();
        for (int idx = tid; idx < 1024; idx += NTHR) {
            const int h = idx >> 7; const v4u* w = (const v4u*)(WUKV + (size_t)(1024 + idx) * 256); const LAS float* o = ol + h * 256; float a = 0.f;
#pragma unroll 4
            for (int i = 0; i < 32; ++i) { const v4u wv = w[i]; const f32x4v o0 = *(const LAS f32x4v*)(o + 8 * i), o1 = *(const LAS f32x4v*)(o + 8 * i + 4);
                a += o0[0] * bf2f(wv.x & 0xffff) + o0[1] * bf2f(wv.x >> 16) + o0[2] * bf2f(wv.y & 0xffff) + o0[3] * bf2f(wv.y >> 16) + o1[0] * bf2f(wv.z & 0xffff) + o1[1] * bf2f(wv.z >> 16) + o1[2] * bf2f(wv.w & 0xffff) + o1[3] * bf2f(wv.w >> 16); }
            O[((size_t)MP + b) * 1024 + idx] = (bf16)f2bf(a);
        }
    }
}
constexpr int NPH = 1 + 4 * 11;
__host__ __device__ constexpr bool phase_exists(int k) {
    if (k == 0) return true;
    const int l = (k - 1) / 11, s = (k - 1) % 11;
    if (l < 2) return !(s >= 2 && s <= 5);
    return s != 3 || l == 2;
}
struct Args { const float* in[21]; float* out; unsigned char* ws; int ph_lo, ph_hi, li, pad; };


__device__ __forceinline__ unsigned long long karg64(int byte_off) {
    unsigned long long v;
    asm volatile("s_load_dwordx2 %0, %1, %2\n\ts_waitcnt lgkmcnt(0)" : "=s"(v) : "s"(__builtin_amdgcn_kernarg_segment_ptr()), "i"(byte_off) : "memory");
    return v;
}
__device__ __forceinline__ int karg32(int byte_off) {
    int v;
    asm volatile("s_load_dword %0, %1, %2\n\ts_waitcnt lgkmcnt(0)" : "=s"(v) : "s"(__builtin_amdgcn_kernarg_segment_ptr()), "i"(byte_off) : "memory");
    return v;
}
#define ARG_IN(i) ((const float*)karg64(8 * (i)))
#define ARG_OUT() ((float*)karg64(8 * 21))
#define ARG_WS() ((unsigned char*)karg64(8 * 22))
struct Ctx { LAS unsigned char* lds; int tid, lane, wave, wg, G, gw, NGW; };
__device__ __forceinline__ Ctx fresh(const Ctx& c0) {
    Ctx c; c.lds = c0.lds; int wv = c0.wave; asm volatile("" : "+s"(wv)); int t = wv * 64 + lane_id_v(); int w = blockIdx.x; asm volatile("" : "+s"(w)); int g = gridDim.x; asm volatile("" : "+s"(g));
    c.tid = t; c.lane = t & 63; c.wave = __builtin_amdgcn_readfirstlane(t >> 6); c.wg = w; c.G = g; c.gw = w * NWAVES + c.wave; c.NGW = g * NWAVES; return c;
}

__device__ __forceinline__ void ph_prologue(const Ctx& c0) {
    const Ctx c = fresh(c0);
    unsigned char* ws = ARG_WS();
    const float* norm_gains = ARG_IN(6);
    LAS float* scr = (LAS float*)(c.lds + c.wave * 16384);
    constexpr int NITEMS = 4096 + 1024 + 11264 + 5632 + 192 + 160 + 192 + 576 + 256 + 1024;
    for (int it = c.gw; it < NITEMS; it += c.NGW) {
        int r = it, l; const float* W; int K, N, kind = 0; bf16* WT; const float* gain = nullptr; float scale = 1.f;
        if (r < 4096) { l = r / 2048; r -= l * 2048; W = ARG_IN(9) + (size_t)l * 1024 * 4096; K = 1024; N = 4096; WT = (bf16*)(ws + WS_WIN) + (size_t)l * 4096 * 1024; gain = norm_gains + (l * 4 + 0) * 1024; }
        else if ((r -= 4096) < 1024) { l = r / 512; r -= l * 512; W = ARG_IN(12) + (size_t)l * 1024 * 1024; K = 1024; N = 1024; WT = (bf16*)(ws + WS_WOUTA) + (size_t)l * 1024 * 1024; }
        else if ((r -= 1024) < 11264) { l = r / 2816; r -= l * 2816; W = ARG_IN(7) + (size_t)l * 1024 * 5632; K = 1024; N = 5632; WT = (bf16*)(ws + WS_WFIN) + (size_t)l * 5632 * 1024; kind = 1; gain = norm_gains + (l * 4 + 2) * 1024; }
        else if ((r -= 11264) < 5632) { l = r / 1408; r -= l * 1408; W = ARG_IN(8) + (size_t)l * 2816 * 1024; K = 2816; N = 1024; WT = (bf16*)(ws + WS_WFOUT) + (size_t)l * 1024 * 2816; }
        else if ((r -= 5632) < 192) { W = ARG_IN(17); K = 1024; N = 384; WT = (bf16*)(ws + WS_WDQ0); gain = norm_gains + (2 * 4 + 0) * 1024; }
        else if ((r -= 192) < 160) { W = ARG_IN(14); K = 1024; N = 320; WT = (bf16*)(ws + WS_WDQ0); kind = 2; gain = ARG_IN(13); }
        else if ((r -= 160) < 192) { W = ARG_IN(17) + (size_t)1024 * 384; K = 1024; N = 384; WT = (bf16*)(ws + WS_WDQ1); gain = norm_gains + (3 * 4 + 0) * 1024; }
        else if ((r -= 192) < 576) { l = r / 288; r -= l * 288; W = ARG_IN(19) + (size_t)l * 384 * 1536; K = 384; N = 1536; WT = (bf16*)(ws + WS_WUQ) + (size_t)l * 1536 * 384; kind = 3; gain = ARG_IN(18) + l * 384; scale = QSCALE; }
        else if ((r -= 576) < 256) { W = ARG_IN(16); K = 256; N = 2048; WT = (bf16*)(ws + WS_WUKV); kind = 4; }
        else { r -= 256; l = r / 512; r -= l * 512; W = ARG_IN(20) + (size_t)l * 1024 * 1024; K = 1024; N = 1024; WT = (bf16*)(ws + WS_WOUTB) + (size_t)l * 1024 * 1024; }
        cvt_item(W, K, N, WT, kind, gain, scale, scr, r, c.lane);
    }
    const size_t gt = (size_t)c.wg * NTHR + c.tid, NT = (size_t)c.G * NTHR;
    { bf16* WDQ0 = (bf16*)(ws + WS_WDQ0); bf16* WDQ1 = (bf16*)(ws + WS_WDQ1);
      for (size_t i = gt; i < (size_t)64 * 1024 / 8; i += NT) ((v4u*)(WDQ0 + (size_t)704 * 1024))[i] = (v4u){0u, 0u, 0u, 0u};
      for (size_t i = gt; i < (size_t)128 * 1024 / 8; i += NT) ((v4u*)(WDQ1 + (size_t)384 * 1024))[i] = (v4u){0u, 0u, 0u, 0u}; }
    { const float* w_ukv = ARG_IN(16); bf16* WUKVN = (bf16*)(ws + WS_WUKVN);
      for (size_t i = gt; i < (size_t)256 * 2048 / 4; i += NT) { const f32x4 v = ((const f32x4*)w_ukv)[i]; v2u w; w.x = pk2(v[0], v[1]); w.y = pk2(v[2], v[3]); ((v2u*)WUKVN)[i] = w; } }
    { float* CS = (float*)(ws + WS_CS);
      for (size_t i = gt; i < (size_t)2049 * 32; i += NT) { const int p = (int)(i >> 5), fi = (int)(i & 31); const double pos = p < 2048 ? (double)p : (double)PAST;
        const double ang = pos * pow(10000.0, -(double)fi / 32.0); CS[2 * i] = (float)cos(ang); CS[2 * i + 1] = (float)sin(ang); } }
    { float* LBT = (float*)(ws + WS_LBT); const float* lb_logits = ARG_IN(10);
      for (size_t i = gt; i < 2048; i += NT) { const int l = (int)(i >> 10), d = (int)(i & 1023); float lb = 0.f;
        if (l == 1) lb = 1.f / (1.f + expf(lb_logits[d] - lb_logits[1024 + d]));
        LBT[2 * i] = logf(fmaxf(lb, 1e-30f)); LBT[2 * i + 1] = log1pf(-lb); } }
    { const float* x_prompt = ARG_IN(0); const float* x_sample = ARG_IN(1); float* X = ARG_OUT(); bf16* HN = (bf16*)(ws + WS_HN);
      for (int m = c.gw; m < M; m += c.NGW) {
        const f32x4* xr = (const f32x4*)(m < MP ? x_prompt + (size_t)m * D : x_sample + (size_t)(m - MP) * D) + c.lane; f32x4* xo = (f32x4*)(X + (size_t)m * D) + c.lane;
        f32x4 v[4]; float s = 0.f;
#pragma unroll
        for (int j = 0; j < 4; ++j) { v[j] = xr[64 * j]; xo[64 * j] = v[j]; s += (v[j][0] * v[j][0] + v[j][1] * v[j][1]) + (v[j][2] * v[j][2] + v[j][3] * v[j][3]); }
        const float r = rsqrtf(wave_sum(s) * (1.f / 1024.f) + EPS);
        v2u* o8 = (v2u*)(HN + (size_t)m * D) + c.lane;
#pragma unroll
        for (int j = 0; j < 4; ++j) { v2u w; w.x = pk2(v[j][0] * r, v[j][1] * r); w.y = pk2(v[j][2] * r, v[j][3] * r); o8[64 * j] = w; }
      } }
}
__device__ __forceinline__ void ph_hgrn_in(const Ctx& c0, int l) {
    const Ctx c = fresh(c0);
    unsigned char* ws = ARG_WS();
    const bf16* HN = (const bf16*)(ws + WS_HN); const bf16* Wt = (const bf16*)(ws + WS_WIN) + (size_t)l * 4096 * 1024; const float* lbt = (const float*)(ws + WS_LBT) + (size_t)l * 2048;
    bf16* QB = (bf16*)(ws + WS_QB); float* GB = (float*)(ws + WS_GB); bf16* VB = (bf16*)(ws + WS_VB); bf16* GATE = (bf16*)(ws + WS_GATE);
    pg8::Gemm g{HN, Wt, MP, 4096, 1024}; pg8::StaticOrder S; S.init(MP, 4096, c.G, c.wg);
    pg8::EpiHgrnIn E{ws, l};
    pg8::gemm_phase<pg8::EpiHgrnIn, pg8::StaticOrder, true, true>(c.lds, g, S, E, c.tid);
    const Ctx c2 = fresh(c0);
    sg_hgrn_in(HN, Wt, QB, GB, VB, GATE, lbt, c2.gw, c2.NGW, c2.lane);
}
__device__ __forceinline__ void ph_hgrn_rec(const Ctx& c0, int l) {
    const Ctx c = fresh(c0);
    unsigned char* ws = ARG_WS(); float* X = ARG_OUT();
    float* st_p = X + (size_t)M * D; float* st_s = st_p + (size_t)2 * BATCH * HA * DK * DV + (size_t)MP * KVL + (size_t)MP * 64;
    hgrn_phase((const bf16*)(ws + WS_QB), (const float*)(ws + WS_GB), (const bf16*)(ws + WS_VB), (const bf16*)(ws + WS_GATE), ARG_IN(11) + (size_t)l * D, ARG_IN(2) + (size_t)l * DB * HA * DK * DV,
                     st_p + (size_t)l * BATCH * HA * DK * DV, st_s + (size_t)l * DB * HA * DK * DV, (bf16*)(ws + WS_OG), c.lds, c.wg, c.G, c.tid);
}
__device__ __forceinline__ void ph_dq(const Ctx& c0, int j) {
    const Ctx c = fresh(c0);
    unsigned char* ws = ARG_WS();
    const int N = (j == 0) ? 768 : 512; const bf16* Wt = (const bf16*)(ws + ((j == 0) ? WS_WDQ0 : WS_WDQ1)); const bf16* HN = (const bf16*)(ws + WS_HN); float* QC = (float*)(ws + WS_QC);
    pg8::Gemm g{HN, Wt, MP, N, 1024}; pg8::StaticOrder S; S.init(MP, N, c.G, c.wg);
    pg8::EpiF32 E{QC, QCP};
    pg8::gemm_phase<pg8::EpiF32, pg8::StaticOrder, true, true>(c.lds, g, S, E, c.tid);
    const Ctx c2 = fresh(c0);
    sg_f32(HN, 1024, Wt, N, QC, QCP, c2.gw, c2.NGW, c2.lane);
}
__device__ __forceinline__ void ph_qnorm(const Ctx& c0, int j) {
    const Ctx c = fresh(c0);
    unsigned char* ws = ARG_WS(); float* X = ARG_OUT();
    float* c_p = X + (size_t)M * D + (size_t)2 * BATCH * HA * DK * DV; float* kr_p = c_p + (size_t)MP * KVL; float* c_s = kr_p + (size_t)MP * 64 + (size_t)2 * DB * HA * DK * DV; float* kr_s = c_s + (size_t)DB * KVL;
    const float* QC = (const float*)(ws + WS_QC); bf16* QAN = (bf16*)(ws + WS_QAN); bf16* CB = (bf16*)(ws + WS_CB); bf16* KRB = (bf16*)(ws + WS_KRB); const float* CS = (const float*)(ws + WS_CS);
    const float* kv_a_norm = ARG_IN(15); const int lane = c.lane;
    for (int m = c.gw; m < M; m += c.NGW) {
        const float* qc = QC + (size_t)m * QCP;
        float v[6]; float s = 0.f;
#pragma unroll
        for (int i = 0; i < 6; ++i) { v[i] = qc[lane + 64 * i]; s += v[i] * v[i]; }
        const float r = rsqrtf(wave_sum(s) * (1.f / 384.f) + EPS);
#pragma unroll
        for (int i = 0; i < 6; ++i) QAN[(size_t)m * QL + lane + 64 * i] = (bf16)f2bf(v[i] * r);
        if (j == 0) {
            float cc[4]; float s2 = 0.f;
#pragma unroll
            for (int i = 0; i < 4; ++i) { cc[i] = qc[384 + lane + 64 * i]; s2 += cc[i] * cc[i]; }
            const float r2 = rsqrtf(wave_sum(s2) * (1.f / 256.f) + EPS);
            float* co = m < MP ? c_p + (size_t)m * KVL : c_s + (size_t)(m - MP) * KVL;
#pragma unroll
            for (int i = 0; i < 4; ++i) { const float o = cc[i] * r2 * kv_a_norm[lane + 64 * i]; co[lane + 64 * i] = o; CB[(size_t)m * KVL + lane + 64 * i] = (bf16)f2bf(o); }
            if (lane < 32) {
                const float x1 = qc[640 + lane], x2 = qc[672 + lane]; const int p = m < MP ? (m & (SEQ - 1)) : 2048;
                const float cs = CS[(size_t)(p * 32 + lane) * 2], sn = CS[(size_t)(p * 32 + lane) * 2 + 1];
                const float o1 = x1 * cs - x2 * sn, o2 = x2 * cs + x1 * sn;
                float* ko = m < MP ? kr_p + (size_t)m * 64 : kr_s + (size_t)(m - MP) * 64;
                ko[lane] = o1; ko[32 + lane] = o2;
                if (m < MP) ((unsigned*)(KRB + (size_t)m * 64))[lane] = pk2(o1, o2);
            }
        }
    }
}
__device__ __forceinline__ void ph_uq(const Ctx& c0, int j) {
    const Ctx c = fresh(c0);
    unsigned char* ws = ARG_WS();
    const bf16* QAN = (const bf16*)(ws + WS_QAN); const bf16* Wt = (const bf16*)(ws + WS_WUQ) + (size_t)j * 1536 * 384; bf16* QN = (bf16*)(ws + WS_QN); bf16* QR = (bf16*)(ws + WS_QR); const float* CS = (const float*)(ws + WS_CS);
    { pg8::Gemm g{QAN, Wt, MP, 1024, QL}; pg8::StaticOrder S; S.init(MP, 1024, c.G, c.wg);
      pg8::EpiBf16Split E{QN, 1024, 0, 0};
      pg8::gemm_phase<pg8::EpiBf16Split, pg8::StaticOrder, true, true>(c.lds, g, S, E, c.tid); }
    { const Ctx c1 = fresh(c0);
      pg8::Gemm g{QAN, Wt + (size_t)1024 * QL, MP, 512, QL}; pg8::StaticOrder S; S.init(MP, 512, c1.G, c1.wg);
      pg8::EpiRope E{ws};
      pg8::gemm_phase<pg8::EpiRope, pg8::StaticOrder, true, true>(c1.lds, g, S, E, c1.tid); }
    const Ctx c2 = fresh(c0);
    sg_uq(QAN, Wt, QN, QR, CS, c2.gw, c2.NGW, c2.lane);
}
__device__ __forceinline__ void ph_kvup(const Ctx& c0) {
    const Ctx c = fresh(c0);
    unsigned char* ws = ARG_WS();
    {
        pg8::Gemm g{(const bf16*)(ws + WS_CB), (const bf16*)(ws + WS_WUKV), MP, 1024, KVL}; pg8::StaticOrder S; S.init(MP, 1024, c.G, c.wg);
        pg8::EpiBf16Split E{(bf16*)(ws + WS_KN), 1024, 0, 0};
        pg8::gemm_phase<pg8::EpiBf16Split, pg8::StaticOrder, true, true>(c.lds, g, S, E, c.tid); }
    {
        const Ctx c1 = fresh(c0);
        pg8::Gemm g{(const bf16*)(ws + WS_WUKV) + (size_t)1024 * KVL, (const bf16*)(ws + WS_CB), 1024, MP, KVL}; pg8::StaticOrder S; S.init(1024, MP, c1.G, c1.wg);
        pg8::EpiBf16Split E{(bf16*)(ws + WS_VV), MP, 0, 0};
        pg8::gemm_phase<pg8::EpiBf16Split, pg8::StaticOrder, true, true>(c1.lds, g, S, E, c1.tid); }
}
__device__ __forceinline__ void ph_attn(const Ctx& c0) {
    const Ctx c = fresh(c0);
    unsigned char* ws = ARG_WS(); float* X = ARG_OUT();
    float* c_s = X + (size_t)M * D + (size_t)2 * BATCH * HA * DK * DV + (size_t)MP * KVL + (size_t)MP * 64 + (size_t)2 * DB * HA * DK * DV; float* kr_s = c_s + (size_t)DB * KVL;
    attn_prompt_phase((const bf16*)(ws + WS_QN), (const bf16*)(ws + WS_QR), (const bf16*)(ws + WS_KN), (const bf16*)(ws + WS_KRB), (const bf16*)(ws + WS_VV), (bf16*)(ws + WS_OG), c.lds, c.wg, c.G, c.tid);
    { const Ctx c2 = fresh(c0); unsigned char* ws2 = ARG_WS();
      decode_phase((const bf16*)(ws2 + WS_QN), (const bf16*)(ws2 + WS_QR), (const bf16*)(ws2 + WS_WUKVN), ARG_IN(3), ARG_IN(4), (const int*)ARG_IN(5), (float*)(ws2 + WS_PART), (float*)(ws2 + WS_PML), (float*)(ws2 + WS_QLAT), c2.lds, c2.wg, c2.G, c2.tid); }

}
__device__ __forceinline__ void ph_combine(const Ctx& c0) {
    const Ctx c = fresh(c0);
    unsigned char* ws = ARG_WS(); float* X = ARG_OUT();
    float* c_s = X + (size_t)M * D + (size_t)2 * BATCH * HA * DK * DV + (size_t)MP * KVL + (size_t)MP * 64 + (size_t)2 * DB * HA * DK * DV; float* kr_s = c_s + (size_t)DB * KVL;
    decode_combine_phase((const float*)(ws + WS_PART), (const float*)(ws + WS_PML), (const float*)(ws + WS_QLAT), c_s, kr_s, (const bf16*)(ws + WS_WUKV), (bf16*)(ws + WS_OG), c.lds, c.wg, c.G, c.tid);
}
__device__ __forceinline__ void ph_mixout(const Ctx& c0, int l) {
    const Ctx c = fresh(c0);
    unsigned char* ws = ARG_WS();
    const bf16* Wt = (l < 2) ? (const bf16*)(ws + WS_WOUTA) + (size_t)l * 1024 * 1024 : (const bf16*)(ws + WS_WOUTB) + (size_t)(l - 2) * 1024 * 1024;
    const bf16* OG = (const bf16*)(ws + WS_OG); float* MIX = (float*)(ws + WS_MIX);
    pg8::Gemm g{OG, Wt, MP, 1024, 1024}; pg8::StaticOrder S; S.init(MP, 1024, c.G, c.wg);
    pg8::EpiF32 E{MIX, 1024};
    pg8::gemm_phase<pg8::EpiF32, pg8::StaticOrder, true, true>(c.lds, g, S, E, c.tid);
    const Ctx c2 = fresh(c0);
    sg_f32(OG, 1024, Wt, 1024, MIX, 1024, c2.gw, c2.NGW, c2.lane);
}
__device__ __forceinline__ void ph_resid(const Ctx& c0, int l, int which) {
    const Ctx c = fresh(c0);
    unsigned char* ws = ARG_WS(); float* X = ARG_OUT(); const float* gain = ARG_IN(6) + (size_t)(l * 4 + which) * D;
    const float* MIX = (const float*)(ws + WS_MIX); bf16* HN = (bf16*)(ws + WS_HN);
    for (int m = c.gw; m < M; m += c.NGW) row_resid_norm(MIX + (size_t)m * D, X + (size_t)m * D, gain, HN + (size_t)m * D, c.lane);
}
__device__ __forceinline__ void ph_ffn_in(const Ctx& c0, int l) {
    const Ctx c = fresh(c0);
    unsigned char* ws = ARG_WS();
    const bf16* HN = (const bf16*)(ws + WS_HN); const bf16* Wt = (const bf16*)(ws + WS_WFIN) + (size_t)l * 5632 * 1024; bf16* ACT = (bf16*)(ws + WS_ACT);
    pg8::Gemm g{HN, Wt, MP, 5632, 1024}; pg8::StaticOrder S; S.init(MP, 5632, c.G, c.wg);
    pg8::EpiSwiglu E{ACT, DFF};
    pg8::gemm_phase<pg8::EpiSwiglu, pg8::StaticOrder, true, true>(c.lds, g, S, E, c.tid);
    const Ctx c2 = fresh(c0);
    sg_swiglu(HN, Wt, ACT, c2.gw, c2.NGW, c2.lane);
}
__device__ __forceinline__ void ph_ffn_out(const Ctx& c0, int l) {
    const Ctx c = fresh(c0);
    unsigned char* ws = ARG_WS();
    const bf16* ACT = (const bf16*)(ws + WS_ACT); const bf16* Wt = (const bf16*)(ws + WS_WFOUT) + (size_t)l * 1024 * 2816; float* MIX = (float*)(ws + WS_MIX);
    pg8::Gemm g{ACT, Wt, MP, 1024, DFF}; pg8::StaticOrder S; S.init(MP, 1024, c.G, c.wg);
    pg8::EpiF32 E{MIX, 1024};
    pg8::gemm_phase<pg8::EpiF32, pg8::StaticOrder, true, true>(c.lds, g, S, E, c.tid);
    const Ctx c2 = fresh(c0);
    sg_f32(ACT, DFF, Wt, 1024, MIX, 1024, c2.gw, c2.NGW, c2.lane);
}

__global__ void __launch_bounds__(NTHR, 2) mk_fwd(Args args) {
    extern __shared__ __attribute__((aligned(16))) unsigned char lds_raw[];
    Ctx c;
    c.lds = (LAS unsigned char*)lds_raw;
    c.tid = 0; c.lane = 0; c.wave = __builtin_amdgcn_readfirstlane((int)threadIdx.x >> 6);
    c.wg = blockIdx.x; c.G = gridDim.x; c.gw = c.wg * NWAVES + c.wave; c.NGW = c.G * NWAVES;
    for (int u = threadIdx.x; u < (LDS_BYTES - RING_BYTES) / 4; u += NTHR) ((LAS unsigned*)(c.lds + RING_BYTES))[u] = 0u;
    __syncthreads();
#define MAKE_BAR(b) XcdBarrier b; b.wave = c.wave; b.bar = (unsigned*)(ARG_WS() + WS_CTL) + CW_BAR + karg32(192) * XCD_BAR_WORDS; b.x = xb_xcc_id(); b.st = (volatile LAS unsigned*)(c.lds + MISC_OFF) + 8
    { MAKE_BAR(b0); if (xb_thread0(c.wave)) (void)xb_add(&b0.bar[XB_XCNT(b0.x)], 1u); }
#define PH_BEGIN(k) { const int lo_ = karg32(184), hi_ = karg32(188); if (lo_ <= (k) && (k) < hi_) { if ((k) > lo_) { MAKE_BAR(bb); xcd_barrier(bb); }
#define PH_END } }
    PH_BEGIN(0) ph_prologue(c); PH_END
    for (int l = 0; l < 4; ++l) {
        const int pb = 1 + l * 11;
        if (l < 2) {
            PH_BEGIN(pb + 0) ph_hgrn_in(c, l); PH_END
            PH_BEGIN(pb + 1) ph_hgrn_rec(c, l); PH_END
        } else {
            PH_BEGIN(pb + 0) ph_dq(c, l - 2); PH_END
            PH_BEGIN(pb + 1) ph_qnorm(c, l - 2); PH_END
            PH_BEGIN(pb + 2) ph_uq(c, l - 2); PH_END
            if (l == 2) { PH_BEGIN(pb + 3) ph_kvup(c); PH_END }
            PH_BEGIN(pb + 4) ph_attn(c); PH_END
            PH_BEGIN(pb + 5) ph_combine(c); PH_END
        }
        PH_BEGIN(pb + 6) ph_mixout(c, l); PH_END
        PH_BEGIN(pb + 7) ph_resid(c, l, 1); PH_END
        PH_BEGIN(pb + 8) ph_ffn_in(c, l); PH_END
        PH_BEGIN(pb + 9) ph_ffn_out(c, l); PH_END
        PH_BEGIN(pb + 10) ph_resid(c, l, 3); PH_END
    }
#undef PH_BEGIN
#undef PH_END
}

#ifndef MK_PER_PHASE
#define MK_PER_PHASE 0
#endif
extern "C" void kernel_launch(void* const* d_in, const int* in_sizes, int n_in, void* d_out, int out_size, void* d_ws, size_t ws_size, hipStream_t stream) {
    static int grid = 0;
    if (grid == 0) {
        int dev = 0, cus = 0, per_cu = 0;
        if (n_in != 21 || ws_size < WS_END) { fprintf(stderr, "kernel_launch: unexpected arguments (n_in %d, ws %zu < %zu)\n", n_in, ws_size, (size_t)WS_END); grid = -1; return; }
        if (hipGetDevice(&dev) != hipSuccess || hipDeviceGetAttribute(&cus, hipDeviceAttributeMultiprocessorCount, dev) != hipSuccess) { grid = -1; return; }
        if (hipFuncSetAttribute((const void*)mk_fwd, hipFuncAttributeMaxDynamicSharedMemorySize, LDS_BYTES) != hipSuccess) { fprintf(stderr, "kernel_launch: hipFuncSetAttribute failed\n"); grid = -1; return; }
        if (hipOccupancyMaxActiveBlocksPerMultiprocessor(&per_cu, (const void*)mk_fwd, NTHR, LDS_BYTES) != hipSuccess || per_cu < 1) fprintf(stderr, "kernel_launch: occupancy query reports %d\n", per_cu);
        (void)hipGetLastError();
        grid = cus;
    }
    if (grid < 0) return;
    (void)hipMemsetAsync((char*)d_ws + WS_CTL, 0, CTL_BYTES, stream);
    Args a{};
    for (int i = 0; i < 21; ++i) a.in[i] = (const float*)d_in[i];
    a.out = (float*)d_out; a.ws = (unsigned char*)d_ws;
#if MK_PER_PHASE
    int li = 0;
    for (int k = 0; k < NPH; ++k) { if (!phase_exists(k)) continue; a.ph_lo = k; a.ph_hi = k + 1; a.li = li++; hipLaunchKernelGGL(mk_fwd, dim3(grid), dim3(NTHR), LDS_BYTES, stream, a); }
#else
    a.ph_lo = 0; a.ph_hi = NPH; a.li = 0;
    hipLaunchKernelGGL(mk_fwd, dim3(grid), dim3(NTHR), LDS_BYTES, stream, a);
#endif
    const hipError_t le = hipPeekAtLastError();
    if (le != hipSuccess) fprintf(stderr, "kernel_launch: launch failed: %s\n", hipGetErrorName(le));
}
```

Before: 4.368 ms.

## Split HGRN2 chunked recurrence into parallel intra-chunk pre, serial chain, and post phases

The per-(batch,head) serial HGRN2 loop is split into three phases. A fully parallel pre-phase computes the decayed q/k, intra-chunk attention output and MFMA-ready fragments for every chunk across all workgroups. A lean chain phase streams those fragments into LDS through a multi-slot DMA ring and only updates the state and the inter-chunk output. A post phase then applies the norm and gate. This moves most of the work off the 64-workgroup serial critical path, at the cost of extra global traffic for intermediates and an extra barrier. It also adds repetition-count macros for profiling and raises the unroll factor in the small-GEMM tile loop.

```diff
diff --git a/kernel.hip b/kernel.hip
--- a/kernel.hip
+++ b/kernel.hip
@@ -435,7 +435,7 @@
     const bf16* bp[NT];
 #pragma unroll
     for (int t = 0; t < NT; ++t) bp[t] = Bt + (size_t)(nrow[t] + (lane & 15)) * K + 8 * (lane >> 4);
-#pragma unroll 4
+#pragma unroll 8
     for (int k = 0; k < K; k += 32) {
         const bf16x8 av = *(const bf16x8*)(ap + k);
 #pragma unroll
@@ -786,120 +786,188 @@
     }
 }
 typedef float f32x4v __attribute__((ext_vector_type(4)));
-__device__ __forceinline__ void hgrn_phase(const bf16* QB, const float* GB, const bf16* VB, const bf16* GATE, const float* gnorm, const float* s0, float* st_p, float* st_s, bf16* OG,
-                                           LAS unsigned char* lds, int wg, int G, int tid) {
-    constexpr int QDP = 272, TP = 80;
+__device__ __forceinline__ float one_minus_exp(float g) { return g > -0.03f ? -g * (1.0f + g * (0.5f + g * (0.16666667f + g * 0.041666668f))) : 1.0f - __expf(g); }
+__device__ __forceinline__ void hgrn_pre_phase(const bf16* QB, const float* GB, const bf16* VB, bf16* QDP, bf16* KLTF, bf16* VTF, float* OI, float* DD, LAS unsigned char* lds, int wg, int G, int tid) {
+    constexpr int QDP_ = 272, TP = 80;
+    LAS unsigned char* QD = lds; LAS unsigned char* KD = QD + 32 * QDP_; LAS unsigned char* KLT = KD + 32 * QDP_; LAS unsigned char* VTt = KLT + 128 * TP; LAS unsigned char* AM = VTt + 128 * TP;
+    LAS float* Dv = (LAS float*)(AM + 32 * TP); LAS float* tot = Dv + 128;
+    const int lane = tid & 63, wave = __builtin_amdgcn_readfirstlane(tid >> 6), l15 = lane & 15, q4 = lane >> 4;
+    const int kc2 = 2 * (tid & 63), tg = tid >> 6;
+    f32x2_t ng[4]; unsigned nq[4], nv[4];
+#define PRE_LOAD(uu) do { const int bh_ = (uu) >> 6, c_ = (uu) & 63; const size_t r_ = (size_t)(bh_ >> 3) * SEQ + 32 * c_; \
+        _Pragma("unroll") for (int i = 0; i < 4; ++i) { const size_t o_ = (r_ + 4 * tg + i) * 1024 + (bh_ & 7) * 128 + kc2; ng[i] = *(const f32x2_t*)(GB + o_); nq[i] = *(const unsigned*)(QB + o_); nv[i] = *(const unsigned*)(VB + o_); } } while (0)
+    if (wg < 64 * (SEQ / 32)) PRE_LOAD(wg);
+    for (int u = wg; u < 64 * (SEQ / 32); u += G) {
+        const int bh = u >> 6, c = u & 63, b = bh >> 3, h = bh & 7; const size_t row0 = (size_t)b * SEQ + 32 * c;
+        float g0[4], g1[4]; unsigned qq[4], vv[4];
+#pragma unroll
+        for (int i = 0; i < 4; ++i) { g0[i] = ng[i][0]; g1[i] = ng[i][1]; qq[i] = nq[i]; vv[i] = nv[i]; }
+        if (u + G < 64 * (SEQ / 32)) PRE_LOAD(u + G);
+        float p0[4], p1[4]; p0[0] = g0[0]; p1[0] = g1[0];
+#pragma unroll
+        for (int i = 1; i < 4; ++i) { p0[i] = p0[i - 1] + g0[i]; p1[i] = p1[i - 1] + g1[i]; }
+        __syncthreads();
+        *(LAS f32x2_t*)(tot + tg * 128 + kc2) = (f32x2_t){p0[3], p1[3]};
+        __syncthreads();
+        float off0 = 0.f, off1 = 0.f, bl0 = 0.f, bl1 = 0.f;
+#pragma unroll
+        for (int j = 0; j < 8; ++j) { const f32x2_t tv = *(const LAS f32x2_t*)(tot + j * 128 + kc2); bl0 += tv[0]; bl1 += tv[1]; if (j < tg) { off0 += tv[0]; off1 += tv[1]; } }
+        const float ebl0 = __expf(fmaxf(bl0, -80.f)), ebl1 = __expf(fmaxf(bl1, -80.f));
+        float kl0[4], kl1[4];
+#pragma unroll
+        for (int i = 0; i < 4; ++i) {
+            const float bc0 = fmaxf(off0 + p0[i], -80.f), bc1 = fmaxf(off1 + p1[i], -80.f);
+            const float kk0 = one_minus_exp(g0[i]), kk1 = one_minus_exp(g1[i]);
+            const float e0 = __expf(bc0), e1 = __expf(bc1), ie0 = __builtin_amdgcn_rcpf(e0), ie1 = __builtin_amdgcn_rcpf(e1);
+            const float qd0 = bf2f(qq[i] & 0xffff) * e0, qd1 = bf2f(qq[i] >> 16) * e1;
+            const float kd0 = kk0 * ie0, kd1 = kk1 * ie1;
+            kl0[i] = kd0 * ebl0; kl1[i] = kd1 * ebl1;
+            *(LAS unsigned*)(QD + (4 * tg + i) * QDP_ + kc2 * 2) = pk2(qd0, qd1);
+            *(LAS unsigned*)(KD + (4 * tg + i) * QDP_ + kc2 * 2) = pk2(kd0, kd1);
+        }
+        *(LAS v2u*)(KLT + kc2 * TP + tg * 8) = (v2u){pk2(kl0[0], kl0[1]), pk2(kl0[2], kl0[3])};
+        *(LAS v2u*)(KLT + (kc2 + 1) * TP + tg * 8) = (v2u){pk2(kl1[0], kl1[1]), pk2(kl1[2], kl1[3])};
+        *(LAS v2u*)(VTt + kc2 * TP + tg * 8) = (v2u){(vv[0] & 0xffffu) | (vv[1] << 16), (vv[2] & 0xffffu) | (vv[3] << 16)};
+        *(LAS v2u*)(VTt + (kc2 + 1) * TP + tg * 8) = (v2u){(vv[0] >> 16) | (vv[1] & 0xffff0000u), (vv[2] >> 16) | (vv[3] & 0xffff0000u)};
+        if (tg == 0) *(LAS f32x2_t*)(Dv + kc2) = (f32x2_t){__expf(bl0), __expf(bl1)};
+        __syncthreads();
+        if (wave < 4) {
+            const int ti = wave >> 1, si = wave & 1; f32x4v a = (f32x4v){0.f, 0.f, 0.f, 0.f};
+            if (si <= ti) {
+#pragma unroll
+                for (int ks = 0; ks < 4; ++ks) {
+                    const bf16x8 af = *(const LAS bf16x8*)(QD + (16 * ti + l15) * QDP_ + 64 * ks + 16 * q4), bfr = *(const LAS bf16x8*)(KD + (16 * si + l15) * QDP_ + 64 * ks + 16 * q4);
+                    a = __builtin_amdgcn_mfma_f32_16x16x32_bf16(af, bfr, a, 0, 0, 0);
+                }
+            }
+#pragma unroll
+            for (int r = 0; r < 4; ++r) { const int t = 16 * ti + 4 * q4 + r, s = 16 * si + l15; *(LAS bf16*)(AM + t * TP + s * 2) = (bf16)f2bf(s <= t ? a[r] : 0.f); }
+        } else {
+            const int w4 = wave - 4;
+#pragma unroll
+            for (int j = 0; j < 2; ++j) {
+                const int idx = 2 * w4 + j, tt = idx >> 2, ks = idx & 3;
+                const LAS unsigned char* qp = QD + (16 * tt + l15) * QDP_ + (32 * ks + 4 * q4) * 2;
+                const v2u a0 = *(const LAS v2u*)qp, a1 = *(const LAS v2u*)(qp + 32);
+                *(v4u*)(QDP + (((size_t)u * 8 + idx) * 64 + lane) * 8) = (v4u){a0.x, a0.y, a1.x, a1.y};
+                *(v4u*)(KLTF + (((size_t)u * 8 + idx) * 64 + lane) * 8) = *(const LAS v4u*)(KLT + (16 * idx + l15) * TP + 16 * q4);
+                *(v4u*)(VTF + (((size_t)u * 8 + idx) * 64 + lane) * 8) = *(const LAS v4u*)(VTt + (16 * idx + l15) * TP + 16 * q4);
+            }
+            if (w4 == 0) { DD[(size_t)u * 128 + lane] = Dv[lane]; DD[(size_t)u * 128 + 64 + lane] = Dv[64 + lane]; }
+        }
+        __syncthreads();
+        {
+            const bf16x8 vtf = *(const LAS bf16x8*)(VTt + (16 * wave + l15) * TP + 16 * q4);
+#pragma unroll
+            for (int tt = 0; tt < 2; ++tt) {
+                const bf16x8 amf = *(const LAS bf16x8*)(AM + (16 * tt + l15) * TP + 16 * q4);
+                const f32x4v o = __builtin_amdgcn_mfma_f32_16x16x32_bf16(amf, vtf, (f32x4v){0.f, 0.f, 0.f, 0.f}, 0, 0, 0);
+#pragma unroll
+                for (int r = 0; r < 4; ++r) OI[(row0 + 16 * tt + 4 * q4 + r) * 1024 + h * 128 + 16 * wave + l15] = o[r];
+            }
+        }
+    }
+}
+#undef PRE_LOAD
+__device__ __forceinline__ void hgrn_chain_phase(const bf16* QB, const float* GB, const bf16* VB, const bf16* GATE, const float* gnorm, const float* s0, float* st_p, float* st_s, bf16* OG,
+                                                 const bf16* QDP, const bf16* KLTF, const bf16* VTF, const float* OI, const float* DD, float* ORAW, LAS unsigned char* lds, int wg, int G, int tid) {
     const int lane = tid & 63, wave = __builtin_amdgcn_readfirstlane(tid >> 6), l15 = lane & 15, q4 = lane >> 4;
     if (wg < 64) {
-        LAS unsigned char* QD = lds; LAS unsigned char* KD = QD + 32 * QDP; LAS unsigned char* KLT = KD + 32 * QDP; LAS unsigned char* VTt = KLT + 128 * TP; LAS unsigned char* AM = VTt + 128 * TP;
-        LAS float* Dv = (LAS float*)(AM + 32 * TP); LAS float* tot = Dv + 128; LAS float* ssq = tot + 512;
-        const int kc = tid & 127, tg = tid >> 7;
-        for (int unit = wg; unit < 64; unit += G) {
-            const int b = unit >> 3, h = unit & 7; const size_t row0 = (size_t)b * SEQ;
-            f32x4v S[8];
-#pragma unroll
-            for (int kt = 0; kt < 8; ++kt) S[kt] = (f32x4v){0.f, 0.f, 0.f, 0.f};
-            const float gn = gnorm[h * 128 + 16 * wave + l15];
-            float gr[8]; unsigned qr[8], vr[8];
-#define HG_LOAD(c) do { _Pragma("unroll") for (int i = 0; i < 8; ++i) { const size_t o_ = (row0 + 32 * (c) + 8 * tg + i) * 1024 + h * 128 + kc; gr[i] = GB[o_]; qr[i] = QB[o_]; vr[i] = VB[o_]; } } while (0)
-            HG_LOAD(0);
-            for (int c = 0; c < SEQ / 32; ++c) {
-                float p[8]; p[0] = gr[0];
-#pragma unroll
-                for (int i = 1; i < 8; ++i) p[i] = p[i - 1] + gr[i];
-                tot[tg * 128 + kc] = p[7];
-                __syncthreads();
-                float off = 0.f, blast = 0.f;
-#pragma unroll
-                for (int j = 0; j < 4; ++j) { const float tv = tot[j * 128 + kc]; blast += tv; if (j < tg) off += tv; }
-                float kl[8];
-#pragma unroll
-                for (int i = 0; i < 8; ++i) {
-                    const float bc = off + p[i], e = __expf(bc), kk = -expm1f(gr[i]);
-                    const float qd = bf2f(qr[i]) * e, kd = kk * __expf(-fmaxf(bc, -80.f)); kl[i] = kk * __expf(blast - bc);
-                    *(LAS bf16*)(QD + (8 * tg + i) * QDP + kc * 2) = (bf16)f2bf(qd);
-                    *(LAS bf16*)(KD + (8 * tg + i) * QDP + kc * 2) = (bf16)f2bf(kd);
+        constexpr int CH_SLOT = 25600, CH_NS = 5;
+        for (int bh = wg; bh < 64; bh += G) {
+            const int b = bh >> 3, h = bh & 7; const size_t row0 = (size_t)b * SEQ; const size_t u0 = (size_t)bh * 64;
+            if (wave >= 4) {
+                const int lw = wave - 4;
+#define CH_DMA(c) do { const size_t ub = u0 + (c); LAS unsigned char* sl = lds + ((c) % CH_NS) * CH_SLOT; \
+                    _Pragma("unroll") for (int i = 0; i < 6; ++i) { const int p = lw + 4 * i; const bf16* src = (p < 8 ? QDP : (p < 16 ? KLTF : VTF)) + ((ub * 8 + (p & 7)) * 64 + lane) * 8; \
+                        __builtin_amdgcn_global_load_lds((const unsigned*)src, (LAS unsigned*)(sl + p * 1024), 16, 0, 0); } \
+                    __builtin_amdgcn_global_load_lds((const unsigned*)(DD + ub * 128 + (lane & 31) * 4), (LAS unsigned*)(sl + 24576), 16, 0, 0); } while (0)
+                CH_DMA(0); CH_DMA(1); CH_DMA(2); CH_DMA(3);
+                for (int c = 0; c < SEQ / 32; ++c) {
+                    if (c <= SEQ / 32 - 4) asm volatile("s_waitcnt vmcnt(21)" ::: "memory"); else asm volatile("s_waitcnt vmcnt(0)" ::: "memory");
+                    __builtin_amdgcn_s_barrier();
+                    asm volatile("" ::: "memory");
+                    if (c + 4 < SEQ / 32) CH_DMA(c + 4);
                 }
-                *(LAS v4u*)(KLT + kc * TP + tg * 16) = (v4u){pk2(kl[0], kl[1]), pk2(kl[2], kl[3]), pk2(kl[4], kl[5]), pk2(kl[6], kl[7])};
-                *(LAS v4u*)(VTt + kc * TP + tg * 16) = (v4u){vr[0] | (vr[1] << 16), vr[2] | (vr[3] << 16), vr[4] | (vr[5] << 16), vr[6] | (vr[7] << 16)};
-                if (tg == 0) Dv[kc] = __expf(blast);
-                __syncthreads();
-                if (c + 1 < SEQ / 32) HG_LOAD(c + 1);
-                unsigned gt[8];
-#pragma unroll
-                for (int i = 0; i < 8; ++i) gt[i] = GATE[(row0 + 32 * c + 16 * (i >> 2) + 4 * q4 + (i & 3)) * 1024 + h * 128 + 16 * wave + l15];
-                if (wave < 4) {
-                    const int ti = wave >> 1, si = wave & 1; f32x4v a = (f32x4v){0.f, 0.f, 0.f, 0.f};
-                    if (si <= ti) {
-#pragma unroll
-                        for (int ks = 0; ks < 4; ++ks) {
-                            const bf16x8 af = *(const LAS bf16x8*)(QD + (16 * ti + l15) * QDP + 64 * ks + 16 * q4), bfr = *(const LAS bf16x8*)(KD + (16 * si + l15) * QDP + 64 * ks + 16 * q4);
-                            a = __builtin_amdgcn_mfma_f32_16x16x32_bf16(af, bfr, a, 0, 0, 0);
+#undef CH_DMA
+            } else {
+                f32x4v S[2][8];
+#pragma unroll
+                for (int s2 = 0; s2 < 2; ++s2)
+#pragma unroll
+                    for (int kt = 0; kt < 8; ++kt) S[s2][kt] = (f32x4v){0.f, 0.f, 0.f, 0.f};
+                for (int c = 0; c < SEQ / 32; ++c) {
+                    asm volatile("s_waitcnt lgkmcnt(0)" ::: "memory");
+                    __builtin_amdgcn_s_barrier();
+                    asm volatile("" ::: "memory");
+                    const LAS unsigned char* sl = lds + (c % CH_NS) * CH_SLOT;
+                    bf16x8 qf[8];
+#pragma unroll
+                    for (int i = 0; i < 8; ++i) qf[i] = *(const LAS bf16x8*)(sl + (i * 64 + lane) * 16);
+                    bf16x8 Sb[2][4];
+#pragma unroll
+                    for (int s2 = 0; s2 < 2; ++s2)
+#pragma unroll
+                        for (int ks = 0; ks < 4; ++ks) { const v4u w = (v4u){cvtpk(S[s2][2 * ks][0], S[s2][2 * ks][1]), cvtpk(S[s2][2 * ks][2], S[s2][2 * ks][3]), cvtpk(S[s2][2 * ks + 1][0], S[s2][2 * ks + 1][1]), cvtpk(S[s2][2 * ks + 1][2], S[s2][2 * ks + 1][3])}; Sb[s2][ks] = __builtin_bit_cast(bf16x8, w); }
+                    asm volatile("s_waitcnt lgkmcnt(0)" ::: "memory");
+                    f32x4v o[2][2];
+#pragma unroll
+                    for (int s2 = 0; s2 < 2; ++s2)
+#pragma unroll
+                        for (int tt = 0; tt < 2; ++tt) o[s2][tt] = (f32x4v){0.f, 0.f, 0.f, 0.f};
+#pragma unroll
+                    for (int ks = 0; ks < 4; ++ks)
+#pragma unroll
+                        for (int s2 = 0; s2 < 2; ++s2)
+#pragma unroll
+                            for (int tt = 0; tt < 2; ++tt) o[s2][tt] = __builtin_amdgcn_mfma_f32_16x16x32_bf16(qf[4 * tt + ks], Sb[s2][ks], o[s2][tt], 0, 0, 0);
+#pragma unroll
+                    for (int s2 = 0; s2 < 2; ++s2)
+#pragma unroll
+                        for (int tt = 0; tt < 2; ++tt)
+#pragma unroll
+                            for (int r = 0; r < 4; ++r) ORAW[(row0 + 32 * c + 16 * tt + 4 * q4 + r) * 1024 + h * 128 + 16 * (2 * wave + s2) + l15] = o[s2][tt][r];
+#pragma unroll
+                    for (int s2 = 0; s2 < 2; ++s2) {
+                        const bf16x8 vf = *(const LAS bf16x8*)(sl + 16384 + ((2 * wave + s2) * 64 + lane) * 16);
+#pragma unroll
+                        for (int kt = 0; kt < 8; ++kt) {
+                            const f32x4v d4 = *(const LAS f32x4v*)(sl + 24576 + (16 * kt + 4 * q4) * 4);
+                            S[s2][kt] = __builtin_amdgcn_mfma_f32_16x16x32_bf16(*(const LAS bf16x8*)(sl + 8192 + (kt * 64 + lane) * 16), vf, S[s2][kt] * d4, 0, 0, 0);
                         }
                     }
-#pragma unroll
-                    for (int r = 0; r < 4; ++r) { const int t = 16 * ti + 4 * q4 + r, s = 16 * si + l15; *(LAS bf16*)(AM + t * TP + s * 2) = (bf16)f2bf(s <= t ? a[r] : 0.f); }
                 }
-                __syncthreads();
-                const bf16x8 vtf = *(const LAS bf16x8*)(VTt + (16 * wave + l15) * TP + 16 * q4);
-                bf16x8 Sb[4];
-#pragma unroll
-                for (int ks = 0; ks < 4; ++ks) { const v4u w = (v4u){pk2(S[2 * ks][0], S[2 * ks][1]), pk2(S[2 * ks][2], S[2 * ks][3]), pk2(S[2 * ks + 1][0], S[2 * ks + 1][1]), pk2(S[2 * ks + 1][2], S[2 * ks + 1][3])}; Sb[ks] = __builtin_bit_cast(bf16x8, w); }
-                f32x4v o[2];
-#pragma unroll
-                for (int tt = 0; tt < 2; ++tt) {
-                    const bf16x8 amf = *(const LAS bf16x8*)(AM + (16 * tt + l15) * TP + 16 * q4);
-                    o[tt] = __builtin_amdgcn_mfma_f32_16x16x32_bf16(amf, vtf, (f32x4v){0.f, 0.f, 0.f, 0.f}, 0, 0, 0);
-#pragma unroll
-                    for (int ks = 0; ks < 4; ++ks) {
-                        const LAS unsigned char* qp = QD + (16 * tt + l15) * QDP + (32 * ks + 4 * q4) * 2;
-                        const v2u a0 = *(const LAS v2u*)qp, a1 = *(const LAS v2u*)(qp + 32);
-                        const v4u av = (v4u){a0.x, a0.y, a1.x, a1.y};
-                        o[tt] = __builtin_amdgcn_mfma_f32_16x16x32_bf16(__builtin_bit_cast(bf16x8, av), Sb[ks], o[tt], 0, 0, 0);
-                    }
+#pragma unroll
+                for (int s2 = 0; s2 < 2; ++s2) {
+                    float* so = st_p + ((size_t)b * HA + h) * DK * DV + 16 * (2 * wave + s2) + l15;
+#pragma unroll
+                    for (int kt = 0; kt < 8; ++kt)
+#pragma unroll
+                        for (int r = 0; r < 4; ++r) so[(size_t)(16 * kt + 4 * q4 + r) * DV] = S[s2][kt][r];
                 }
-#pragma unroll
-                for (int kt = 0; kt < 8; ++kt) {
-                    const f32x4v d4 = *(const LAS f32x4v*)(Dv + 16 * kt + 4 * q4);
-                    const bf16x8 klf = *(const LAS bf16x8*)(KLT + (16 * kt + l15) * TP + 16 * q4);
-                    S[kt] = __builtin_amdgcn_mfma_f32_16x16x32_bf16(klf, vtf, S[kt] * d4, 0, 0, 0);
-                }
-#pragma unroll
-                for (int tt = 0; tt < 2; ++tt)
-#pragma unroll
-                    for (int r = 0; r < 4; ++r) { float ss = o[tt][r] * o[tt][r]; ss += shx(ss, 1, lane); ss += shx(ss, 2, lane); ss += shx(ss, 4, lane); ss += shx(ss, 8, lane);
-                        if (l15 == 0) ssq[(16 * tt + 4 * q4 + r) * 8 + wave] = ss; }
-                __syncthreads();
-#pragma unroll
-                for (int tt = 0; tt < 2; ++tt)
-#pragma unroll
-                    for (int r = 0; r < 4; ++r) { const int t = 16 * tt + 4 * q4 + r;
-                        const f32x4v s0v = *(const LAS f32x4v*)(ssq + t * 8), s1v = *(const LAS f32x4v*)(ssq + t * 8 + 4);
-                        const float rs = rsqrtf(((s0v[0] + s0v[1]) + (s0v[2] + s0v[3]) + (s1v[0] + s1v[1]) + (s1v[2] + s1v[3])) * (1.f / 128.f) + EPS);
-                        OG[(row0 + 32 * c + t) * 1024 + h * 128 + 16 * wave + l15] = (bf16)f2bf(o[tt][r] * rs * gn * bf2f(gt[4 * tt + r])); }
             }
-#undef HG_LOAD
-            float* so = st_p + ((size_t)b * HA + h) * DK * DV + 16 * wave + l15;
-#pragma unroll
-            for (int kt = 0; kt < 8; ++kt)
-#pragma unroll
-                for (int r = 0; r < 4; ++r) so[(size_t)(16 * kt + 4 * q4 + r) * DV] = S[kt][r];
+            asm volatile("s_waitcnt vmcnt(0) lgkmcnt(0)" ::: "memory");
             __syncthreads();
+            __syncthreads();
         }
     }
     if (G <= 64 || wg >= 64) {
-        LAS float* sq = (LAS float*)lds; LAS float* sf = sq + 128; LAS float* skk = sf + 128; LAS float* sv = skk + 128; LAS float* red = sv + 128; LAS float* po = red + 16;
+        LAS float* red = (LAS float*)lds; LAS float* po = red + 16;
         const int first = G > 64 ? wg - 64 : wg, step = G > 64 ? G - 64 : G;
+        const int dv4 = (tid & 31) * 4, kg = tid >> 5;
+        f32x4v sn_[8]; float gq[8], qk[8]; f32x4v vv_;
+#define SM_LOAD(un) do { const int b_ = (un) >> 3, h_ = (un) & 7; const size_t ib = ((size_t)MP + b_) * 1024 + h_ * 128; const size_t sb_ = ((size_t)b_ * HA + h_) * DK * DV; \
+            _Pragma("unroll") for (int i = 0; i < 8; ++i) { const int k = kg + 16 * i; sn_[i] = *(const f32x4v*)(s0 + sb_ + (size_t)k * DV + dv4); gq[i] = GB[ib + k]; qk[i] = bf2f(QB[ib + k]); } \
+            { const v2u vw = *(const v2u*)(VB + ib + dv4); vv_ = (f32x4v){bf2f(vw.x & 0xffff), bf2f(vw.x >> 16), bf2f(vw.y & 0xffff), bf2f(vw.y >> 16)}; } } while (0)
+        if (first < DB * HA) SM_LOAD(first);
         for (int unit = first; unit < DB * HA; unit += step) {
             const int b = unit >> 3, h = unit & 7; const size_t idx = ((size_t)MP + b) * 1024 + h * 128 + (tid & 127); const size_t sb = ((size_t)b * HA + h) * DK * DV;
+            f32x4v oacc = (f32x4v){0.f, 0.f, 0.f, 0.f};
+#pragma unroll
+            for (int i = 0; i < 8; ++i) { const int k = kg + 16 * i; const float f = __expf(gq[i]), kk = one_minus_exp(gq[i]);
+                const f32x4v sn = sn_[i] * f + vv_ * kk; *(f32x4v*)(st_s + sb + (size_t)k * DV + dv4) = sn; oacc += sn * qk[i]; }
+            if (unit + step < DB * HA) SM_LOAD(unit + step);
             __syncthreads();
-            if (tid < 128) { sq[tid] = bf2f(QB[idx]); const float g = GB[idx]; sf[tid] = expf(g); skk[tid] = -expm1f(g); sv[tid] = bf2f(VB[idx]); }
-            __syncthreads();
-            const int dv4 = (tid & 31) * 4, kg = tid >> 5;
-            const f32x4v vv = *(const LAS f32x4v*)(sv + dv4); f32x4v oacc = (f32x4v){0.f, 0.f, 0.f, 0.f};
-#pragma unroll
-            for (int i = 0; i < 8; ++i) { const int k = kg + 16 * i; const f32x4v s = *(const f32x4v*)(s0 + sb + (size_t)k * DV + dv4);
-                const f32x4v sn = s * sf[k] + vv * skk[k]; *(f32x4v*)(st_s + sb + (size_t)k * DV + dv4) = sn; oacc += sn * sq[k]; }
             *(LAS f32x4v*)(po + kg * 128 + dv4) = oacc;
             __syncthreads();
             float ov = 0.f;
@@ -912,6 +980,33 @@
             __syncthreads();
             if (tid < 128) { const float rs = rsqrtf((red[0] + red[1]) * (1.f / 128.f) + EPS); OG[idx] = (bf16)f2bf(ov * rs * gnorm[h * 128 + tid] * bf2f(GATE[idx])); }
         }
+#undef SM_LOAD
+    }
+}
+__device__ __forceinline__ void hgrn_post_phase(const float* ORAW, const float* OI, const bf16* GATE, const float* gnorm, bf16* OG, int gw, int NGW, int lane) {
+    f32x4v gn[4];
+#pragma unroll
+    for (int j = 0; j < 4; ++j) gn[j] = *(const f32x4v*)(gnorm + 16 * lane + 4 * j);
+    for (int row = gw; row < MP; row += 2 * NGW) {
+        f32x4v x[2][4]; v4u gt[2][2];
+#pragma unroll
+        for (int r = 0; r < 2; ++r) { const int rw = row + r * NGW; if (rw < MP) { const size_t base = (size_t)rw * 1024 + 16 * lane;
+#pragma unroll
+                for (int j = 0; j < 4; ++j) x[r][j] = *(const f32x4v*)(ORAW + base + 4 * j) + *(const f32x4v*)(OI + base + 4 * j);
+                gt[r][0] = *(const v4u*)(GATE + base); gt[r][1] = *(const v4u*)(GATE + base + 8); } }
+#pragma unroll
+        for (int r = 0; r < 2; ++r) { const int rw = row + r * NGW; if (rw < MP) { const size_t base = (size_t)rw * 1024 + 16 * lane;
+                float ss = 0.f;
+#pragma unroll
+                for (int j = 0; j < 4; ++j) ss += (x[r][j][0] * x[r][j][0] + x[r][j][1] * x[r][j][1]) + (x[r][j][2] * x[r][j][2] + x[r][j][3] * x[r][j][3]);
+                ss += shx(ss, 1, lane); ss += shx(ss, 2, lane); ss += shx(ss, 4, lane);
+                const float rs = rsqrtf(ss * (1.f / 128.f) + EPS);
+                v4u w0, w1; const v4u g0 = gt[r][0], g1 = gt[r][1];
+                w0.x = pk2(x[r][0][0] * rs * gn[0][0] * bf2f(g0.x & 0xffff), x[r][0][1] * rs * gn[0][1] * bf2f(g0.x >> 16)); w0.y = pk2(x[r][0][2] * rs * gn[0][2] * bf2f(g0.y & 0xffff), x[r][0][3] * rs * gn[0][3] * bf2f(g0.y >> 16));
+                w0.z = pk2(x[r][1][0] * rs * gn[1][0] * bf2f(g0.z & 0xffff), x[r][1][1] * rs * gn[1][1] * bf2f(g0.z >> 16)); w0.w = pk2(x[r][1][2] * rs * gn[1][2] * bf2f(g0.w & 0xffff), x[r][1][3] * rs * gn[1][3] * bf2f(g0.w >> 16));
+                w1.x = pk2(x[r][2][0] * rs * gn[2][0] * bf2f(g1.x & 0xffff), x[r][2][1] * rs * gn[2][1] * bf2f(g1.x >> 16)); w1.y = pk2(x[r][2][2] * rs * gn[2][2] * bf2f(g1.y & 0xffff), x[r][2][3] * rs * gn[2][3] * bf2f(g1.y >> 16));
+                w1.z = pk2(x[r][3][0] * rs * gn[3][0] * bf2f(g1.z & 0xffff), x[r][3][1] * rs * gn[3][1] * bf2f(g1.z >> 16)); w1.w = pk2(x[r][3][2] * rs * gn[3][2] * bf2f(g1.w & 0xffff), x[r][3][3] * rs * gn[3][3] * bf2f(g1.w >> 16));
+                *(v4u*)(OG + base) = w0; *(v4u*)(OG + base + 8) = w1; } }
     }
 }
 __device__ __forceinline__ void decode_phase(const bf16* QN, const bf16* QR, const bf16* WUKVN, const float* cache_c, const float* cache_kr, const int* page_table,
@@ -1046,7 +1141,7 @@
 __host__ __device__ constexpr bool phase_exists(int k) {
     if (k == 0) return true;
     const int l = (k - 1) / 11, s = (k - 1) % 11;
-    if (l < 2) return !(s >= 2 && s <= 5);
+    if (l < 2) return !(s >= 4 && s <= 5);
     return s != 3 || l == 2;
 }
 struct Args { const float* in[21]; float* out; unsigned char* ws; int ph_lo, ph_hi, li, pad; };
@@ -1065,6 +1160,27 @@
 #define ARG_IN(i) ((const float*)karg64(8 * (i)))
 #define ARG_OUT() ((float*)karg64(8 * 21))
 #define ARG_WS() ((unsigned char*)karg64(8 * 22))
+#ifndef REP_GEMM
+#define REP_GEMM 1
+#endif
+#ifndef REP_SG
+#define REP_SG 1
+#endif
+#ifndef REP_ATTN
+#define REP_ATTN 1
+#endif
+#ifndef REP_DEC
+#define REP_DEC 1
+#endif
+#ifndef REP_HPRE
+#define REP_HPRE 1
+#endif
+#ifndef REP_HGRN
+#define REP_HGRN 1
+#endif
+#ifndef REP_BAR
+#define REP_BAR 1
+#endif
 struct Ctx { LAS unsigned char* lds; int tid, lane, wave, wg, G, gw, NGW; };
 __device__ __forceinline__ Ctx fresh(const Ctx& c0) {
     Ctx c; c.lds = c0.lds; int wv = c0.wave; asm volatile("" : "+s"(wv)); int t = wv * 64 + lane_id_v(); int w = blockIdx.x; asm volatile("" : "+s"(w)); int g = gridDim.x; asm volatile("" : "+s"(g));
@@ -1123,16 +1239,27 @@
     bf16* QB = (bf16*)(ws + WS_QB); float* GB = (float*)(ws + WS_GB); bf16* VB = (bf16*)(ws + WS_VB); bf16* GATE = (bf16*)(ws + WS_GATE);
     pg8::Gemm g{HN, Wt, MP, 4096, 1024}; pg8::StaticOrder S; S.init(MP, 4096, c.G, c.wg);
     pg8::EpiHgrnIn E{ws, l};
-    pg8::gemm_phase<pg8::EpiHgrnIn, pg8::StaticOrder, true, true>(c.lds, g, S, E, c.tid);
+    for (int r_ = 0; r_ < REP_GEMM; ++r_) pg8::gemm_phase<pg8::EpiHgrnIn, pg8::StaticOrder, true, true>(c.lds, g, S, E, c.tid);
     const Ctx c2 = fresh(c0);
-    sg_hgrn_in(HN, Wt, QB, GB, VB, GATE, lbt, c2.gw, c2.NGW, c2.lane);
+    for (int r_ = 0; r_ < REP_SG; ++r_) sg_hgrn_in(HN, Wt, QB, GB, VB, GATE, lbt, c2.gw, c2.NGW, c2.lane);
+}
+__device__ __forceinline__ void ph_hgrn_pre(const Ctx& c0) {
+    const Ctx c = fresh(c0);
+    unsigned char* ws = ARG_WS();
+    for (int r_ = 0; r_ < REP_HPRE; ++r_) hgrn_pre_phase((const bf16*)(ws + WS_QB), (const float*)(ws + WS_GB), (const bf16*)(ws + WS_VB), (bf16*)(ws + WS_KN), (bf16*)(ws + WS_VV), (bf16*)(ws + WS_QN), (float*)(ws + WS_ACT), (float*)(ws + WS_QC), c.lds, c.wg, c.G, c.tid);
 }
 __device__ __forceinline__ void ph_hgrn_rec(const Ctx& c0, int l) {
     const Ctx c = fresh(c0);
     unsigned char* ws = ARG_WS(); float* X = ARG_OUT();
     float* st_p = X + (size_t)M * D; float* st_s = st_p + (size_t)2 * BATCH * HA * DK * DV + (size_t)MP * KVL + (size_t)MP * 64;
-    hgrn_phase((const bf16*)(ws + WS_QB), (const float*)(ws + WS_GB), (const bf16*)(ws + WS_VB), (const bf16*)(ws + WS_GATE), ARG_IN(11) + (size_t)l * D, ARG_IN(2) + (size_t)l * DB * HA * DK * DV,
-                     st_p + (size_t)l * BATCH * HA * DK * DV, st_s + (size_t)l * DB * HA * DK * DV, (bf16*)(ws + WS_OG), c.lds, c.wg, c.G, c.tid);
+    for (int r_ = 0; r_ < REP_HGRN; ++r_) hgrn_chain_phase((const bf16*)(ws + WS_QB), (const float*)(ws + WS_GB), (const bf16*)(ws + WS_VB), (const bf16*)(ws + WS_GATE), ARG_IN(11) + (size_t)l * D, ARG_IN(2) + (size_t)l * DB * HA * DK * DV,
+                     st_p + (size_t)l * BATCH * HA * DK * DV, st_s + (size_t)l * DB * HA * DK * DV, (bf16*)(ws + WS_OG),
+                     (const bf16*)(ws + WS_KN), (const bf16*)(ws + WS_VV), (const bf16*)(ws + WS_QN), (const float*)(ws + WS_ACT), (const float*)(ws + WS_QC), (float*)(ws + WS_MIX), c.lds, c.wg, c.G, c.tid);
+}
+__device__ __forceinline__ void ph_hgrn_post(const Ctx& c0, int l) {
+    const Ctx c = fresh(c0);
+    unsigned char* ws = ARG_WS();
+    hgrn_post_phase((const float*)(ws + WS_MIX), (const float*)(ws + WS_ACT), (const bf16*)(ws + WS_GATE), ARG_IN(11) + (size_t)l * D, (bf16*)(ws + WS_OG), c.gw, c.NGW, c.lane);
 }
 __device__ __forceinline__ void ph_dq(const Ctx& c0, int j) {
     const Ctx c = fresh(c0);
@@ -1140,9 +1267,9 @@
     const int N = (j == 0) ? 768 : 512; const bf16* Wt = (const bf16*)(ws + ((j == 0) ? WS_WDQ0 : WS_WDQ1)); const bf16* HN = (const bf16*)(ws + WS_HN); float* QC = (float*)(ws + WS_QC);
     pg8::Gemm g{HN, Wt, MP, N, 1024}; pg8::StaticOrder S; S.init(MP, N, c.G, c.wg);
     pg8::EpiF32 E{QC, QCP};
-    pg8::gemm_phase<pg8::EpiF32, pg8::StaticOrder, true, true>(c.lds, g, S, E, c.tid);
+    for (int r_ = 0; r_ < REP_GEMM; ++r_) pg8::gemm_phase<pg8::EpiF32, pg8::StaticOrder, true, true>(c.lds, g, S, E, c.tid);
     const Ctx c2 = fresh(c0);
-    sg_f32(HN, 1024, Wt, N, QC, QCP, c2.gw, c2.NGW, c2.lane);
+    for (int r_ = 0; r_ < REP_SG; ++r_) sg_f32(HN, 1024, Wt, N, QC, QCP, c2.gw, c2.NGW, c2.lane);
 }
 __device__ __forceinline__ void ph_qnorm(const Ctx& c0, int j) {
     const Ctx c = fresh(c0);
@@ -1183,13 +1310,13 @@
     const bf16* QAN = (const bf16*)(ws + WS_QAN); const bf16* Wt = (const bf16*)(ws + WS_WUQ) + (size_t)j * 1536 * 384; bf16* QN = (bf16*)(ws + WS_QN); bf16* QR = (bf16*)(ws + WS_QR); const float* CS = (const float*)(ws + WS_CS);
     { pg8::Gemm g{QAN, Wt, MP, 1024, QL}; pg8::StaticOrder S; S.init(MP, 1024, c.G, c.wg);
       pg8::EpiBf16Split E{QN, 1024, 0, 0};
-      pg8::gemm_phase<pg8::EpiBf16Split, pg8::StaticOrder, true, true>(c.lds, g, S, E, c.tid); }
+      for (int r_ = 0; r_ < REP_GEMM; ++r_) pg8::gemm_phase<pg8::EpiBf16Split, pg8::StaticOrder, true, true>(c.lds, g, S, E, c.tid); }
     { const Ctx c1 = fresh(c0);
       pg8::Gemm g{QAN, Wt + (size_t)1024 * QL, MP, 512, QL}; pg8::StaticOrder S; S.init(MP, 512, c1.G, c1.wg);
       pg8::EpiRope E{ws};
-      pg8::gemm_phase<pg8::EpiRope, pg8::StaticOrder, true, true>(c1.lds, g, S, E, c1.tid); }
+      for (int r_ = 0; r_ < REP_GEMM; ++r_) pg8::gemm_phase<pg8::EpiRope, pg8::StaticOrder, true, true>(c1.lds, g, S, E, c1.tid); }
     const Ctx c2 = fresh(c0);
-    sg_uq(QAN, Wt, QN, QR, CS, c2.gw, c2.NGW, c2.lane);
+    for (int r_ = 0; r_ < REP_SG; ++r_) sg_uq(QAN, Wt, QN, QR, CS, c2.gw, c2.NGW, c2.lane);
 }
 __device__ __forceinline__ void ph_kvup(const Ctx& c0) {
     const Ctx c = fresh(c0);
@@ -1197,20 +1324,20 @@
     {
         pg8::Gemm g{(const bf16*)(ws + WS_CB), (const bf16*)(ws + WS_WUKV), MP, 1024, KVL}; pg8::StaticOrder S; S.init(MP, 1024, c.G, c.wg);
         pg8::EpiBf16Split E{(bf16*)(ws + WS_KN), 1024, 0, 0};
-        pg8::gemm_phase<pg8::EpiBf16Split, pg8::StaticOrder, true, true>(c.lds, g, S, E, c.tid); }
+        for (int r_ = 0; r_ < REP_GEMM; ++r_) pg8::gemm_phase<pg8::EpiBf16Split, pg8::StaticOrder, true, true>(c.lds, g, S, E, c.tid); }
     {
         const Ctx c1 = fresh(c0);
         pg8::Gemm g{(const bf16*)(ws + WS_WUKV) + (size_t)1024 * KVL, (const bf16*)(ws + WS_CB), 1024, MP, KVL}; pg8::StaticOrder S; S.init(1024, MP, c1.G, c1.wg);
         pg8::EpiBf16Split E{(bf16*)(ws + WS_VV), MP, 0, 0};
-        pg8::gemm_phase<pg8::EpiBf16Split, pg8::StaticOrder, true, true>(c1.lds, g, S, E, c1.tid); }
+        for (int r_ = 0; r_ < REP_GEMM; ++r_) pg8::gemm_phase<pg8::EpiBf16Split, pg8::StaticOrder, true, true>(c1.lds, g, S, E, c1.tid); }
 }
 __device__ __forceinline__ void ph_attn(const Ctx& c0) {
     const Ctx c = fresh(c0);
     unsigned char* ws = ARG_WS(); float* X = ARG_OUT();
     float* c_s = X + (size_t)M * D + (size_t)2 * BATCH * HA * DK * DV + (size_t)MP * KVL + (size_t)MP * 64 + (size_t)2 * DB * HA * DK * DV; float* kr_s = c_s + (size_t)DB * KVL;
-    attn_prompt_phase((const bf16*)(ws + WS_QN), (const bf16*)(ws + WS_QR), (const bf16*)(ws + WS_KN), (const bf16*)(ws + WS_KRB), (const bf16*)(ws + WS_VV), (bf16*)(ws + WS_OG), c.lds, c.wg, c.G, c.tid);
+    for (int r_ = 0; r_ < REP_ATTN; ++r_) attn_prompt_phase((const bf16*)(ws + WS_QN), (const bf16*)(ws + WS_QR), (const bf16*)(ws + WS_KN), (const bf16*)(ws + WS_KRB), (const bf16*)(ws + WS_VV), (bf16*)(ws + WS_OG), c.lds, c.wg, c.G, c.tid);
     { const Ctx c2 = fresh(c0); unsigned char* ws2 = ARG_WS();
-      decode_phase((const bf16*)(ws2 + WS_QN), (const bf16*)(ws2 + WS_QR), (const bf16*)(ws2 + WS_WUKVN), ARG_IN(3), ARG_IN(4), (const int*)ARG_IN(5), (float*)(ws2 + WS_PART), (float*)(ws2 + WS_PML), (float*)(ws2 + WS_QLAT), c2.lds, c2.wg, c2.G, c2.tid); }
+      for (int r_ = 0; r_ < REP_DEC; ++r_) decode_phase((const bf16*)(ws2 + WS_QN), (const bf16*)(ws2 + WS_QR), (const bf16*)(ws2 + WS_WUKVN), ARG_IN(3), ARG_IN(4), (const int*)ARG_IN(5), (float*)(ws2 + WS_PART), (float*)(ws2 + WS_PML), (float*)(ws2 + WS_QLAT), c2.lds, c2.wg, c2.G, c2.tid); }
 
 }
 __device__ __forceinline__ void ph_combine(const Ctx& c0) {
@@ -1226,9 +1353,9 @@
     const bf16* OG = (const bf16*)(ws + WS_OG); float* MIX = (float*)(ws + WS_MIX);
     pg8::Gemm g{OG, Wt, MP, 1024, 1024}; pg8::StaticOrder S; S.init(MP, 1024, c.G, c.wg);
     pg8::EpiF32 E{MIX, 1024};
-    pg8::gemm_phase<pg8::EpiF32, pg8::StaticOrder, true, true>(c.lds, g, S, E, c.tid);
+    for (int r_ = 0; r_ < REP_GEMM; ++r_) pg8::gemm_phase<pg8::EpiF32, pg8::StaticOrder, true, true>(c.lds, g, S, E, c.tid);
     const Ctx c2 = fresh(c0);
-    sg_f32(OG, 1024, Wt, 1024, MIX, 1024, c2.gw, c2.NGW, c2.lane);
+    for (int r_ = 0; r_ < REP_SG; ++r_) sg_f32(OG, 1024, Wt, 1024, MIX, 1024, c2.gw, c2.NGW, c2.lane);
 }
 __device__ __forceinline__ void ph_resid(const Ctx& c0, int l, int which) {
     const Ctx c = fresh(c0);
@@ -1242,9 +1369,9 @@
     const bf16* HN = (const bf16*)(ws + WS_HN); const bf16* Wt = (const bf16*)(ws + WS_WFIN) + (size_t)l * 5632 * 1024; bf16* ACT = (bf16*)(ws + WS_ACT);
     pg8::Gemm g{HN, Wt, MP, 5632, 1024}; pg8::StaticOrder S; S.init(MP, 5632, c.G, c.wg);
     pg8::EpiSwiglu E{ACT, DFF};
-    pg8::gemm_phase<pg8::EpiSwiglu, pg8::StaticOrder, true, true>(c.lds, g, S, E, c.tid);
+    for (int r_ = 0; r_ < REP_GEMM; ++r_) pg8::gemm_phase<pg8::EpiSwiglu, pg8::StaticOrder, true, true>(c.lds, g, S, E, c.tid);
     const Ctx c2 = fresh(c0);
-    sg_swiglu(HN, Wt, ACT, c2.gw, c2.NGW, c2.lane);
+    for (int r_ = 0; r_ < REP_SG; ++r_) sg_swiglu(HN, Wt, ACT, c2.gw, c2.NGW, c2.lane);
 }
 __device__ __forceinline__ void ph_ffn_out(const Ctx& c0, int l) {
     const Ctx c = fresh(c0);
@@ -1252,9 +1379,9 @@
     const bf16* ACT = (const bf16*)(ws + WS_ACT); const bf16* Wt = (const bf16*)(ws + WS_WFOUT) + (size_t)l * 1024 * 2816; float* MIX = (float*)(ws + WS_MIX);
     pg8::Gemm g{ACT, Wt, MP, 1024, DFF}; pg8::StaticOrder S; S.init(MP, 1024, c.G, c.wg);
     pg8::EpiF32 E{MIX, 1024};
-    pg8::gemm_phase<pg8::EpiF32, pg8::StaticOrder, true, true>(c.lds, g, S, E, c.tid);
+    for (int r_ = 0; r_ < REP_GEMM; ++r_) pg8::gemm_phase<pg8::EpiF32, pg8::StaticOrder, true, true>(c.lds, g, S, E, c.tid);
     const Ctx c2 = fresh(c0);
-    sg_f32(ACT, DFF, Wt, 1024, MIX, 1024, c2.gw, c2.NGW, c2.lane);
+    for (int r_ = 0; r_ < REP_SG; ++r_) sg_f32(ACT, DFF, Wt, 1024, MIX, 1024, c2.gw, c2.NGW, c2.lane);
 }
 
 __global__ void __launch_bounds__(NTHR, 2) mk_fwd(Args args) {
@@ -1267,14 +1394,20 @@
     __syncthreads();
 #define MAKE_BAR(b) XcdBarrier b; b.wave = c.wave; b.bar = (unsigned*)(ARG_WS() + WS_CTL) + CW_BAR + karg32(192) * XCD_BAR_WORDS; b.x = xb_xcc_id(); b.st = (volatile LAS unsigned*)(c.lds + MISC_OFF) + 8
     { MAKE_BAR(b0); if (xb_thread0(c.wave)) (void)xb_add(&b0.bar[XB_XCNT(b0.x)], 1u); }
-#define PH_BEGIN(k) { const int lo_ = karg32(184), hi_ = karg32(188); if (lo_ <= (k) && (k) < hi_) { if ((k) > lo_) { MAKE_BAR(bb); xcd_barrier(bb); }
+#define PH_BEGIN(k) { const int lo_ = karg32(184), hi_ = karg32(188); if (lo_ <= (k) && (k) < hi_) { if ((k) > lo_) { MAKE_BAR(bb); for (int r_ = 0; r_ < REP_BAR; ++r_) xcd_barrier(bb); }
 #define PH_END } }
     PH_BEGIN(0) ph_prologue(c); PH_END
     for (int l = 0; l < 4; ++l) {
         const int pb = 1 + l * 11;
         if (l < 2) {
             PH_BEGIN(pb + 0) ph_hgrn_in(c, l); PH_END
-            PH_BEGIN(pb + 1) ph_hgrn_rec(c, l); PH_END
+            PH_BEGIN(pb + 1) ph_hgrn_pre(c); PH_END
+            PH_BEGIN(pb + 2) ph_hgrn_rec(c, l);
+#ifdef PROBE_HREC2
+            ph_hgrn_rec(c, l);
+#endif
+            PH_END
+            PH_BEGIN(pb + 3) ph_hgrn_post(c, l); PH_END
         } else {
             PH_BEGIN(pb + 0) ph_dq(c, l - 2); PH_END
             PH_BEGIN(pb + 1) ph_qnorm(c, l - 2); PH_END
```

After: 4.160 ms. 4.8% less time.
